# Kernel optimization log

Measured on AMD Instinct MI355X. Metric: run time of the kernel, lower is better.

The kernel has to match this reference:

```python
import numpy as np
import jax
import jax.numpy as jnp
from jax import lax


D_MODEL = 1024
BATCH = 8
SEQ = 4096
DEPTH = 4

EPS = 1e-6
ROPE_THETA = 10000.0
NEG = -1e30
TINY = 1e-30
Q_BLOCK = 128

NSA_HEADS = 8
NSA_KV_GROUPS = 2
NSA_HEAD_DIM = 64
CMP_BLOCK = 32
CMP_STRIDE = 16
CMP_HIDDEN = 4 * NSA_HEAD_DIM
SLC_BLOCK = 64
SLC_TOPK = 16
N_LOCAL_FORCED = 2
FORCE_BONUS = 1e4
SLC_Q_BLOCK = 64
WINDOW = 512

MLA_HEADS = 8
MLA_Q_LORA = 256
MLA_KV_LORA = 128
MLA_NOPE = 64
MLA_ROPE = 32
MLA_V = 64

D_FF = 4 * D_MODEL

NSA_Q_COLS = NSA_HEADS * NSA_HEAD_DIM
NSA_KV_COLS = 2 * NSA_KV_GROUPS * NSA_HEAD_DIM
NSA_GATE_COLS = 3 * NSA_HEADS
IN_SPLITS = (NSA_Q_COLS, NSA_KV_COLS, NSA_KV_COLS, NSA_KV_COLS, NSA_GATE_COLS,
             MLA_Q_LORA, MLA_KV_LORA, MLA_ROPE, D_MODEL, D_MODEL)
IN_COLS = sum(IN_SPLITS)


def rms_norm(x, g):
    xf = x.astype(jnp.float32)
    y = xf * lax.rsqrt(jnp.mean(xf * xf, axis=-1, keepdims=True) + EPS)
    return (y * g.astype(jnp.float32)).astype(x.dtype)


def rope(x, pos):
    d = x.shape[-1]
    inv = ROPE_THETA ** (-jnp.arange(0, d, 2, dtype=jnp.float32) / d)
    ang = pos.astype(jnp.float32)[:, None] * inv[None, :]
    cos, sin = jnp.cos(ang), jnp.sin(ang)
    x1, x2 = jnp.split(x.astype(jnp.float32), 2, axis=-1)
    out = jnp.concatenate([x1 * cos - x2 * sin, x1 * sin + x2 * cos], axis=-1)
    return out.astype(x.dtype)


def masked_softmax(s, mask):
    sf = jnp.where(mask, s.astype(jnp.float32), NEG)
    m = jnp.max(sf, axis=-1, keepdims=True)
    e = jnp.where(mask, jnp.exp(sf - m), 0.0)
    p = e / jnp.maximum(jnp.sum(e, axis=-1, keepdims=True), TINY)
    return p.astype(s.dtype)


def split_cols(t):
    offsets = np.cumsum(np.array(IN_SPLITS))[:-1].tolist()
    return jnp.split(t, offsets, axis=-1)


def overlap_matrix(n_cmp, n_slc):
    start = np.arange(n_cmp) * CMP_STRIDE
    sel = np.arange(n_slc) * SLC_BLOCK
    lo = np.maximum(start[:, None], sel[None, :])
    hi = np.minimum(start[:, None] + CMP_BLOCK, sel[None, :] + SLC_BLOCK)
    return (np.clip(hi - lo, 0, None) / CMP_BLOCK).astype(np.float32)


_gather_bg = jax.vmap(jax.vmap(lambda t, i: t[i]))


def nsa_attention(q_flat, kv_cmp, kv_slc, kv_win, gate_logits, cmp_pe, cmp_w1, cmp_w2, pos):
    B, S, _ = q_flat.shape
    G, R, hd = NSA_KV_GROUPS, NSA_HEADS // NSA_KV_GROUPS, NSA_HEAD_DIM
    scale = hd ** -0.5
    q = rope(q_flat.reshape(B, S, G, R, hd).transpose(0, 2, 3, 1, 4), pos)

    def split_kv(kv):
        a = kv.reshape(B, S, 2, G, hd).transpose(2, 0, 3, 1, 4)
        return rope(a[0], pos), a[1]

    k_c, v_c = split_kv(kv_cmp)
    k_s, v_s = split_kv(kv_slc)
    k_w, v_w = split_kv(kv_win)

    n_cmp = (S - CMP_BLOCK) // CMP_STRIDE + 1
    blk_idx = jnp.arange(n_cmp)[:, None] * CMP_STRIDE + jnp.arange(CMP_BLOCK)[None, :]

    def compress(t, j):
        tb = t[:, :, blk_idx] + cmp_pe[j]
        h = jax.nn.silu(tb.reshape(B, G, n_cmp, CMP_BLOCK * hd) @ cmp_w1[j])
        return h @ cmp_w2[j]

    kc = compress(k_c, 0)
    vc = compress(v_c, 1)
    cmp_end = jnp.arange(n_cmp) * CMP_STRIDE + CMP_BLOCK - 1
    cmp_mask = cmp_end[None, :] <= pos[:, None]
    s_cmp = jnp.einsum('bgrsd,bgnd->bgrsn', q, kc) * scale
    p_cmp = masked_softmax(s_cmp, cmp_mask)
    o_cmp = jnp.einsum('bgrsn,bgnd->bgrsd', p_cmp, vc)

    n_slc = S // SLC_BLOCK
    k_top = min(SLC_TOPK, n_slc)
    ov = jnp.asarray(overlap_matrix(n_cmp, n_slc))
    imp = jnp.einsum('bgrsn,nj->bgsj', p_cmp.astype(jnp.float32), ov)
    blk = jnp.arange(n_slc)[None, :]
    cur = (pos // SLC_BLOCK)[:, None]
    causal = blk <= cur
    forced = (blk == 0) | ((cur - blk >= 0) & (cur - blk < N_LOCAL_FORCED))
    score = jnp.where(causal, imp + jnp.where(forced, FORCE_BONUS, 0.0), NEG)
    vals, sel_idx = lax.top_k(score, k_top)
    sel_ok = vals > 0.5 * NEG

    QS = SLC_Q_BLOCK
    nq = S // QS
    qc = jnp.moveaxis(q.reshape(B, G, R, nq, QS, hd), 3, 0)
    ic = jnp.moveaxis(sel_idx.reshape(B, G, nq, QS, k_top), 2, 0)
    okc = jnp.moveaxis(sel_ok.reshape(B, G, nq, QS, k_top), 2, 0)
    pc = pos.reshape(nq, QS)

    def slc_block(args):
        qb, ib, okb, tb = args
        tok = (ib[..., None] * SLC_BLOCK + jnp.arange(SLC_BLOCK)).reshape(
            ib.shape[:-1] + (ib.shape[-1] * SLC_BLOCK,))
        kg = _gather_bg(k_s, tok)
        vg = _gather_bg(v_s, tok)
        mask = jnp.repeat(okb, SLC_BLOCK, axis=-1) & (tok <= tb[:, None])
        s = jnp.einsum('bgrqd,bgqtd->bgrqt', qb, kg) * scale
        p = masked_softmax(s, mask[:, :, None])
        return jnp.einsum('bgrqt,bgqtd->bgrqd', p, vg)

    o_slc = lax.map(slc_block, (qc, ic, okc, pc))
    o_slc = jnp.moveaxis(o_slc, 0, 3).reshape(B, G, R, S, hd)

    nb = S // Q_BLOCK
    pad = ((0, 0), (0, 0), (WINDOW, 0), (0, 0))
    band = jnp.arange(nb)[:, None] * Q_BLOCK + jnp.arange(Q_BLOCK + WINDOW)[None, :]
    kband = jnp.moveaxis(jnp.pad(k_w, pad)[:, :, band], 2, 0)
    vband = jnp.moveaxis(jnp.pad(v_w, pad)[:, :, band], 2, 0)
    kpos = band - WINDOW
    qw = jnp.moveaxis(q.reshape(B, G, R, nb, Q_BLOCK, hd), 3, 0)
    pw = pos.reshape(nb, Q_BLOCK)

    def win_block(args):
        qb, kb, vb, tq, tk = args
        diff = tq[:, None] - tk[None, :]
        mask = (tk[None, :] >= 0) & (diff >= 0) & (diff < WINDOW)
        s = jnp.einsum('bgrqd,bgkd->bgrqk', qb, kb) * scale
        p = masked_softmax(s, mask)
        return jnp.einsum('bgrqk,bgkd->bgrqd', p, vb)

    o_win = lax.map(win_block, (qw, kband, vband, pw, kpos))
    o_win = jnp.moveaxis(o_win, 0, 3).reshape(B, G, R, S, hd)

    g = jax.nn.sigmoid(gate_logits).reshape(B, S, 3, G, R).transpose(2, 0, 3, 4, 1)[..., None]
    o = g[0] * o_cmp + g[1] * o_slc + g[2] * o_win
    return o.transpose(0, 3, 1, 2, 4).reshape(B, S, NSA_HEADS * hd)


def mla_attention(cq, ckv, k_rope_raw, q_norm, kv_norm, w_uq, w_ukv, pos):
    B, S, _ = cq.shape
    H = MLA_HEADS
    dq = MLA_NOPE + MLA_ROPE
    q = (rms_norm(cq, q_norm) @ w_uq).reshape(B, S, H, dq).transpose(0, 2, 1, 3)
    q = jnp.concatenate([q[..., :MLA_NOPE], rope(q[..., MLA_NOPE:], pos)], axis=-1)
    kv = (rms_norm(ckv, kv_norm) @ w_ukv).reshape(B, S, H, MLA_NOPE + MLA_V).transpose(0, 2, 1, 3)
    k_nope, v = kv[..., :MLA_NOPE], kv[..., MLA_NOPE:]
    k_pe = rope(k_rope_raw[:, None], pos)
    k = jnp.concatenate([k_nope, jnp.broadcast_to(k_pe, (B, H, S, MLA_ROPE))], axis=-1)
    scale = dq ** -0.5
    nb = S // Q_BLOCK
    qc = jnp.moveaxis(q.reshape(B, H, nb, Q_BLOCK, dq), 2, 0)
    pc = pos.reshape(nb, Q_BLOCK)

    def blk(args):
        qb, tq = args
        s = jnp.einsum('bhqd,bhkd->bhqk', qb, k) * scale
        p = masked_softmax(s, tq[:, None] >= pos[None, :])
        return jnp.einsum('bhqk,bhkd->bhqd', p, v)

    o = jnp.moveaxis(lax.map(blk, (qc, pc)), 0, 2).reshape(B, H, S, MLA_V)
    return o.transpose(0, 2, 1, 3).reshape(B, S, H * MLA_V)


def setup_inputs(seed: int = 0) -> dict:
    key = jax.random.key(seed)
    ks = jax.random.split(key, 20)
    L = DEPTH
    hd = NSA_HEAD_DIM

    def nrm(k, shape, scale):
        return jax.random.normal(k, shape, jnp.float32) * scale

    def gain(k, shape):
        return 1.0 + nrm(k, shape, 0.02)

    return {
        'x': nrm(ks[0], (BATCH, SEQ, D_MODEL), 1.0),
        'attn_norm': gain(ks[1], (L, D_MODEL)),
        'w_in': nrm(ks[2], (L, D_MODEL, IN_COLS), D_MODEL ** -0.5),
        'cmp_pe': nrm(ks[3], (L, 2, CMP_BLOCK, hd), 0.1),
        'cmp_w1': nrm(ks[4], (L, 2, CMP_BLOCK * hd, CMP_HIDDEN), (CMP_BLOCK * hd) ** -0.5),
        'cmp_w2': nrm(ks[5], (L, 2, CMP_HIDDEN, hd), CMP_HIDDEN ** -0.5),
        'nsa_w_o': nrm(ks[6], (L, NSA_Q_COLS, D_MODEL), NSA_Q_COLS ** -0.5),
        'mla_q_norm': gain(ks[7], (L, MLA_Q_LORA)),
        'mla_kv_norm': gain(ks[8], (L, MLA_KV_LORA)),
        'mla_w_uq': nrm(ks[9], (L, MLA_Q_LORA, MLA_HEADS * (MLA_NOPE + MLA_ROPE)), MLA_Q_LORA ** -0.5),
        'mla_w_ukv': nrm(ks[10], (L, MLA_KV_LORA, MLA_HEADS * (MLA_NOPE + MLA_V)), MLA_KV_LORA ** -0.5),
        'mla_w_o': nrm(ks[11], (L, MLA_HEADS * MLA_V, D_MODEL), (MLA_HEADS * MLA_V) ** -0.5),
        'w_out': nrm(ks[12], (L, D_MODEL, D_MODEL), D_MODEL ** -0.5),
        'mlp_norm': gain(ks[13], (L, D_MODEL)),
        'w_up': nrm(ks[14], (L, D_MODEL, D_FF), D_MODEL ** -0.5),
        'w_down': nrm(ks[15], (L, D_FF, D_MODEL), D_FF ** -0.5),
        'final_norm': gain(ks[16], (D_MODEL,)),
    }


def reference(x, attn_norm, w_in, cmp_pe, cmp_w1, cmp_w2, nsa_w_o, mla_q_norm, mla_kv_norm,
              mla_w_uq, mla_w_ukv, mla_w_o, w_out, mlp_norm, w_up, w_down, final_norm):
    S = x.shape[1]
    pos = jnp.arange(S, dtype=jnp.int32)
    for l in range(DEPTH):
        xn = rms_norm(x, attn_norm[l])
        (nsa_q, kv_c, kv_s, kv_w, nsa_g, cq, ckv, k_rope_raw,
         gate_a, gate_b) = split_cols(xn @ w_in[l])
        o_a = nsa_attention(nsa_q, kv_c, kv_s, kv_w, nsa_g, cmp_pe[l], cmp_w1[l], cmp_w2[l], pos)
        o_b = mla_attention(cq, ckv, k_rope_raw, mla_q_norm[l], mla_kv_norm[l],
                            mla_w_uq[l], mla_w_ukv[l], pos)
        merged = (jax.nn.sigmoid(gate_a) * (o_a @ nsa_w_o[l])
                  + jax.nn.sigmoid(gate_b) * (o_b @ mla_w_o[l]))
        x = x + merged @ w_out[l]
        hn = rms_norm(x, mlp_norm[l])
        x = x + jnp.square(jax.nn.relu(hn @ w_up[l])) @ w_down[l]
    return rms_norm(x, final_norm)
```

## Files before the change

### kernel.hip

```cpp
#include <hip/hip_runtime.h>
#include <hip/hip_cooperative_groups.h>
#include <cstdio>
#include <cstdint>
namespace cg = cooperative_groups;

#ifndef EXP_NOATTN
#define EXP_NOATTN 0
#endif
#ifndef ATT_STATIC
#define ATT_STATIC 0
#endif
#ifndef EXP_ATT
#define EXP_ATT 0
#endif
#ifndef DUP_MASK
#define DUP_MASK 0
#endif
#ifndef MK_MULTI
#define MK_MULTI 0
#endif

#define LAS __attribute__((address_space(3)))
#define DI __device__ __forceinline__
typedef unsigned short bf16_t;
typedef short bf16x8 __attribute__((ext_vector_type(8)));
typedef float f32x4 __attribute__((ext_vector_type(4)));
typedef float f32x2 __attribute__((ext_vector_type(2)));
typedef float f32x16 __attribute__((ext_vector_type(16)));
typedef unsigned u32x4 __attribute__((ext_vector_type(4)));
typedef unsigned u32x2 __attribute__((ext_vector_type(2)));
typedef __bf16 bf16v2 __attribute__((ext_vector_type(2)));

DI unsigned pk2(float lo, float hi) { f32x2 v = {lo, hi}; return __builtin_bit_cast(unsigned, __builtin_convertvector(v, bf16v2)); }
DI bf16_t f2bf(float x) { return (bf16_t)(pk2(x, 0.f) & 0xffffu); }
DI float bflo(unsigned w) { return __uint_as_float(w << 16); }
DI float bfhi(unsigned w) { return __uint_as_float(w & 0xffff0000u); }
DI float sigmoidf_(float x) { return 1.f / (1.f + __expf(-x)); }
DI float ex2(float x) { return __builtin_amdgcn_exp2f(x); }
DI int my_tid() { int t = threadIdx.x; asm volatile("" : "+v"(t)); return t; }

constexpr int NB = 8, S = 4096, D = 1024, NL = 4, M = NB * S, FF = 4096;
constexpr int NIN = 3840;
constexpr int IN_COLS = 3768;
constexpr float EPS = 1e-6f;
constexpr float LOG2E = 1.4426950408889634f;

constexpr size_t MiB = 1u << 20;
constexpr size_t WS_CTL = 0;
constexpr size_t WS_BAR = 16384;
constexpr size_t WS_CB1 = 4096;
constexpr size_t WS_RSQ = 65536;
constexpr size_t WS_RSKV = 65536 + 131072;
constexpr size_t WS_CS64 = 1 * MiB;
constexpr size_t WS_CS32 = 2 * MiB;
constexpr size_t WS_WIN = 3 * MiB;
constexpr size_t WS_W1T = WS_WIN + (size_t)NIN * 1024 * 2;
constexpr size_t WS_W2T = WS_W1T + 2 * MiB;
constexpr size_t WS_WOAB = WS_W2T + 256 * 1024;
constexpr size_t WS_WUQ = WS_WOAB + 2 * MiB;
constexpr size_t WS_WUKV = WS_WUQ + 384 * 1024;
constexpr size_t WS_WOUT = 16 * MiB;
constexpr size_t WS_WUP = 18 * MiB;
constexpr size_t WS_WDN = 26 * MiB;
constexpr size_t WS_XN = 34 * MiB;
constexpr size_t WS_GA = 98 * MiB;
constexpr size_t WS_GB = 162 * MiB;
constexpr size_t WS_QN = 226 * MiB;
constexpr size_t WS_KCV = 258 * MiB;
constexpr size_t WS_KS = 274 * MiB, WS_KW = 282 * MiB, WS_VST = 290 * MiB, WS_VWT = 298 * MiB;
constexpr size_t WS_CQ = 306 * MiB, WS_T6 = 322 * MiB, WS_KPE = 338 * MiB, WS_GN = 340 * MiB;
constexpr size_t WS_QM = 343 * MiB, WS_KM = 391 * MiB, WS_VMT = 423 * MiB, WS_HC = 455 * MiB;
constexpr size_t WS_KCMP = 459 * MiB, WS_VCMPT = WS_KCMP + 512 * 1024;
constexpr size_t WS_MG = 226 * MiB;
constexpr size_t WS_HF = 98 * MiB;
constexpr size_t WS_PQ = 460 * MiB;
constexpr size_t WS_PKV = 461 * MiB;
constexpr size_t WS_END = 462 * MiB;
static_assert(WS_WUKV + 512 * 1024 <= WS_WOUT, "ws map");

constexpr int LDS_BYTES = 147456;
constexpr int MISC_OFF = 131072;
constexpr int AT_K = 0, AT_V = 13312, AT_BUF = 22528  , AT_IMP = 45056, AT_SEL = 61440, AT_LIST = 61952, AT_CNT = 62208, AT_ACC = 65536;

namespace pg8 {
constexpr int BM = 256, BK = 64, HALF = 128, HTB = HALF * BK * 2, NXCD = 8, WGM = 8;
__host__ __device__ __forceinline__ int lds_byte(int r, int c) { const int st = (r >> 4) * 2 + (c >> 5), rr = r & 15, cc = c & 31, ob = rr * 64 + cc * 2; return st * 1024 + (ob ^ (((ob >> 9) & 1) << 5)); }
__host__ __device__ __forceinline__ void stage_rc(int b, int& R, int& C) { const int st = b / 1024, sb = b % 1024, swz = sb ^ (((sb >> 9) & 1) << 5); R = (st >> 1) * 16 + swz / 64; C = (st & 1) * 32 + (swz % 64) / 2; }
__host__ __device__ __forceinline__ int perm32(int rho) { const int n = rho >> 4, i = rho & 15; return 8 * (i >> 2) + 4 * n + (i & 3); }

struct Unit { int pm, pn; };
struct Gemm { const bf16_t* A; const bf16_t* Bt; int lda; int K; };

struct StaticOrder {
    int nM, nN, nwg, G, c;
    __device__ void init(int M_, int N_, int G_, int c_) { nM = M_ / BM; nN = N_ / BM; nwg = nM * nN; G = G_; c = c_; }
    __device__ bool next(int i, Unit& u) const {
        const long L = (long)i * G + c; if (L >= nwg) return false;
        int wgid = (int)L; { const int q = nwg / NXCD, r = nwg % NXCD, xcd = wgid % NXCD, off = wgid / NXCD; wgid = (xcd < r ? xcd * (q + 1) : r * (q + 1) + (xcd - r) * q) + off; }
        const int nig = WGM * nN, gid = wgid / nig, fm = gid * WGM, gsz = (nM - fm) < WGM ? (nM - fm) : WGM;
        u.pm = fm + ((wgid % nig) % gsz); u.pn = (wgid % nig) / gsz; return true;
    }
};
struct CmpOrder {
    int G, c;
    __device__ bool next(int i, Unit& u) const { const int L = i * G + c; if (L >= 32) return false; u.pm = L; u.pn = L >> 4; return true; }
};

template <class Epi, class Sched>
__device__ __forceinline__ void gemm_phase(LAS unsigned char* lds, const Gemm g, const Sched& S, const Epi& E) {
    const int tid = my_tid(), wid = __builtin_amdgcn_readfirstlane(tid >> 6), lane = tid & 63, wr = wid >> 2, wc = wid & 3, fr = lane & 15, fq = lane >> 4;
    const int K = g.K, nt = K / BK, lda = g.lda;
    unsigned voffA, voffB;
    { int R, C; stage_rc(tid * 16, R, C); const int Rb = (R & ~31) + perm32(R & 31);
        voffA = (unsigned)(R * lda + C) * 2u; voffB = (unsigned)(Rb * K + C) * 2u; }
    const size_t qvoffA = (size_t)64 * lda * 2, qvoffB = (size_t)64 * K * 2;
    const size_t kstep = (size_t)(BK * 2);
    const size_t hstepA = (size_t)HALF * lda * 2, hstepB = (size_t)HALF * K * 2;
    const size_t tstepA = 2 * hstepA, tstepB = 2 * hstepB;
    const unsigned ldsw = (unsigned)wid * 1024u;
    const int aoff = lds_byte(wr * 64 + fr, fq * 8), boff = lds_byte(wc * 32 + fr, fq * 8);
#define PG8_SA(b, h) (((b) * 2 + (h)) * HTB)
#define PG8_SB(b, h) ((4 + (b) * 2 + (h)) * HTB)
#define PG8_STAGE(bufoff, gbase, voff) do { _Pragma("unroll") for (int _i = 0; _i < 2; ++_i) \
        __builtin_amdgcn_global_load_lds((const unsigned*)((const char*)(gbase) + (size_t)_i * q##voff + (voff)), (LAS unsigned*)(lds + (bufoff) + ldsw + _i * 8192), 16, 0, 0); } while (0)
#define PG8_LDA(dst, b, h) do { _Pragma("unroll") for (int m = 0; m < 4; ++m) _Pragma("unroll") for (int k = 0; k < 2; ++k) dst[m][k] = *(const LAS bf16x8*)(lds + PG8_SA(b, h) + aoff + m * 2048 + k * 1024); } while (0)
#define PG8_LDB(dst, b, h) do { _Pragma("unroll") for (int n = 0; n < 2; ++n) _Pragma("unroll") for (int k = 0; k < 2; ++k) dst[n][k] = *(const LAS bf16x8*)(lds + PG8_SB(b, h) + boff + n * 2048 + k * 1024); } while (0)
#define PG8_MMA(ai, bj, At, Bt) do { __builtin_amdgcn_s_setprio(1); _Pragma("unroll") for (int m = 0; m < 4; ++m) _Pragma("unroll") for (int n = 0; n < 2; ++n) _Pragma("unroll") for (int k = 0; k < 2; ++k) \
        acc[ai][bj][m][n] = __builtin_amdgcn_mfma_f32_16x16x32_bf16(Bt[n][k], At[m][k], acc[ai][bj][m][n], 0, 0, 0); __builtin_amdgcn_s_setprio(0); } while (0)
#define PG8_WAIT_V(n) asm volatile("s_waitcnt vmcnt(" #n ")" ::: "memory")
#define PG8_WAIT_L(n) asm volatile("s_waitcnt lgkmcnt(" #n ")" ::: "memory")
#define PG8_BAR __builtin_amdgcn_s_barrier()
#define PG8_SCHED __builtin_amdgcn_sched_barrier(0)
    Unit cur, nxt; int ui = 0;
    if (!S.next(0, cur)) return;
    f32x4 acc[2][2][4][2];
#pragma unroll
    for (int a = 0; a < 2; ++a)
#pragma unroll
        for (int b = 0; b < 2; ++b)
#pragma unroll
            for (int m = 0; m < 4; ++m)
#pragma unroll
                for (int n = 0; n < 2; ++n) acc[a][b][m][n] = (f32x4){0.f, 0.f, 0.f, 0.f};
    bf16x8 At[4][2], B0[2][2], B1[2][2];
    const char* cA = (const char*)g.A + (size_t)cur.pm * tstepA; const char* cB = (const char*)g.Bt + (size_t)cur.pn * tstepB;
    PG8_STAGE(PG8_SB(0, 0), cB, voffB); PG8_STAGE(PG8_SB(0, 1), cB + hstepB, voffB); PG8_STAGE(PG8_SA(0, 0), cA, voffA); PG8_STAGE(PG8_SA(0, 1), cA + hstepA, voffA);
    if (wr == 1) PG8_BAR;
    PG8_WAIT_V(2); PG8_BAR;
    PG8_STAGE(PG8_SB(1, 0), cB + kstep, voffB); PG8_STAGE(PG8_SA(1, 0), cA + kstep, voffA); PG8_STAGE(PG8_SB(1, 1), cB + hstepB + kstep, voffB);
    PG8_WAIT_V(6); PG8_BAR;
    for (;;) {
        const bool has_next = S.next(ui + 1, nxt);
        const char* nA = has_next ? (const char*)g.A + (size_t)nxt.pm * tstepA : cA; const char* nB = has_next ? (const char*)g.Bt + (size_t)nxt.pn * tstepB : cB;
        for (int t = 0; t < nt; t += 2) {
            const bool last = (t == nt - 2);
            const char* a1 = cA + (size_t)(t + 1) * kstep;
            const char* a2 = last ? nA : cA + (size_t)(t + 2) * kstep; const char* b2 = last ? nB : cB + (size_t)(t + 2) * kstep;
            const char* a3 = a2 + kstep; const char* b3 = b2 + kstep;
            PG8_LDB(B0, 0, 0); PG8_LDB(B1, 0, 1); PG8_SCHED; PG8_LDA(At, 0, 0); PG8_STAGE(PG8_SA(1, 1), a1 + hstepA, voffA);
            PG8_WAIT_V(8); PG8_WAIT_L(0); PG8_BAR; PG8_MMA(0, 0, At, B0); PG8_MMA(0, 1, At, B1); PG8_BAR; PG8_SCHED;
            PG8_LDA(At, 0, 1); PG8_STAGE(PG8_SB(0, 0), b2, voffB); PG8_STAGE(PG8_SB(0, 1), b2 + hstepB, voffB); PG8_STAGE(PG8_SA(0, 0), a2, voffA);
            PG8_WAIT_V(8); PG8_WAIT_L(0); PG8_BAR; PG8_MMA(1, 0, At, B0); PG8_MMA(1, 1, At, B1); PG8_BAR; PG8_SCHED;
            PG8_LDB(B0, 1, 0); PG8_LDB(B1, 1, 1); PG8_SCHED; PG8_LDA(At, 1, 0); PG8_STAGE(PG8_SA(0, 1), a2 + hstepA, voffA);
            PG8_WAIT_V(8); PG8_WAIT_L(0); PG8_BAR; PG8_MMA(0, 0, At, B0); PG8_MMA(0, 1, At, B1); PG8_BAR; PG8_SCHED;
            PG8_LDA(At, 1, 1); PG8_STAGE(PG8_SB(1, 0), b3, voffB); PG8_STAGE(PG8_SB(1, 1), b3 + hstepB, voffB); PG8_STAGE(PG8_SA(1, 0), a3, voffA);
            PG8_WAIT_V(8); PG8_WAIT_L(0); PG8_BAR; PG8_MMA(1, 0, At, B0); PG8_MMA(1, 1, At, B1); PG8_BAR; PG8_SCHED;
        }
        if (wr == 0) PG8_BAR;
        E(acc, cur, wr, wc, fr, fq);
        if (!has_next) break;
#pragma unroll
        for (int a = 0; a < 2; ++a)
#pragma unroll
            for (int b = 0; b < 2; ++b)
#pragma unroll
                for (int m = 0; m < 4; ++m)
#pragma unroll
                    for (int n = 0; n < 2; ++n) acc[a][b][m][n] = (f32x4){0.f, 0.f, 0.f, 0.f};
        cur = nxt; cA = nA; cB = nB; ++ui;
        if (wr == 1) PG8_BAR;
    }
    PG8_WAIT_V(0);
    PG8_BAR;
#undef PG8_SA
#undef PG8_SB
#undef PG8_STAGE
#undef PG8_LDA
#undef PG8_LDB
#undef PG8_MMA
#undef PG8_WAIT_V
#undef PG8_WAIT_L
#undef PG8_BAR
#undef PG8_SCHED
}
}
using pg8::Unit;

DI void store8(bf16_t* p, const float (&v)[8]) { u32x4 w = {pk2(v[0], v[1]), pk2(v[2], v[3]), pk2(v[4], v[5]), pk2(v[6], v[7])}; *(u32x4*)p = w; }
DI void rope8(float (&v)[8], const f32x2* cs) {
    const f32x4 c0 = *(const f32x4*)cs, c1 = *(const f32x4*)(cs + 2);
    const float co[4] = {c0[0], c0[2], c1[0], c1[2]}, si[4] = {c0[1], c0[3], c1[1], c1[3]};
#pragma unroll
    for (int k = 0; k < 4; ++k) { const float a = v[2 * k], b = v[2 * k + 1]; v[2 * k] = a * co[k] - b * si[k]; v[2 * k + 1] = a * si[k] + b * co[k]; }
}
DI float sumsq_fq(const float (&v)[8]) {
    float s = 0.f;
#pragma unroll
    for (int e = 0; e < 8; ++e) s += v[e] * v[e];
    s += __shfl_xor(s, 16); s += __shfl_xor(s, 32); return s;
}

template <class Impl> struct EpiWrap : Impl {
    static constexpr bool MID = false;
    DI void operator()(const f32x4 (&acc)[2][2][4][2], const Unit& u, int wr, int wc, int, int) const {
        const int t2 = my_tid(), fr = t2 & 15, fq = (t2 >> 4) & 3;
#pragma unroll
        for (int ai = 0; ai < 2; ++ai)
#pragma unroll
            for (int m = 0; m < 4; ++m)
#pragma unroll
                for (int bj = 0; bj < 2; ++bj) {
                    const f32x4 a0 = acc[ai][bj][m][0], a1 = acc[ai][bj][m][1];
                    float v[8] = {a0[0], a0[1], a0[2], a0[3], a1[0], a1[1], a1[2], a1[3]};
                    this->chunk(u.pm * 256 + ai * 128 + wr * 64 + m * 16 + fr, u.pn, bj * 128 + wc * 32 + 8 * fq, v);
                }
    }
};

#define WSP(T, off) ((T*)(ws + (off)))
struct EpiInImpl {
    unsigned char* ws;
    DI void chunk(int row, int pn, int cc, float (&v)[8]) const {
        const int pos = row & (S - 1), b = row >> 12;
        bf16_t* const QN = WSP(bf16_t, WS_QN); bf16_t* const KCV = WSP(bf16_t, WS_KCV); bf16_t* const CQ = WSP(bf16_t, WS_CQ); bf16_t* const T6 = WSP(bf16_t, WS_T6);
        bf16_t* const KPE = WSP(bf16_t, WS_KPE); float* const GN = WSP(float, WS_GN); float* const PQ = WSP(float, WS_PQ); float* const PKV = WSP(float, WS_PKV);
        const f32x2* const CS64 = WSP(const f32x2, WS_CS64); const f32x2* const CS32 = WSP(const f32x2, WS_CS32);
        if (pn < 2) {
            rope8(v, CS64 + pos * 32 + ((cc & 63) >> 1));
            store8(QN + (size_t)row * 512 + pn * 256 + cc, v);
        } else if (pn < 5) {
            const int kv = cc >> 7, g = (cc >> 6) & 1, p = cc & 63, bg = b * 2 + g;
            if (kv == 0) {
                rope8(v, CS64 + pos * 32 + (p >> 1));
                bf16_t* dst = WSP(bf16_t, pn == 2 ? WS_KCV : (pn == 3 ? WS_KS : WS_KW));
                store8(dst + ((size_t)bg * S + pos) * 64 + p, v);
            } else if (pn == 2) {
                store8(KCV + ((size_t)(16 + bg) * S + pos) * 64 + p, v);
            } else {
                bf16_t* dst = WSP(bf16_t, pn == 3 ? WS_VST : WS_VWT);
#pragma unroll
                for (int e = 0; e < 8; ++e) dst[((size_t)bg * 64 + p + e) * S + pos] = f2bf(v[e]);
            }
        } else if (pn == 5) {
            store8(CQ + (size_t)row * 256 + cc, v);
            const float s = sumsq_fq(v);
            if ((threadIdx.x & 48) == 0) PQ[(size_t)row * 8 + (cc >> 5)] = s;
        } else if (pn == 6) {
            store8(T6 + (size_t)row * 256 + cc, v);
            if (cc < 128) {
                const float s = sumsq_fq(v);
                if ((threadIdx.x & 48) == 0) PKV[(size_t)row * 4 + (cc >> 5)] = s;
            } else if (cc < 160) {
                rope8(v, CS32 + pos * 16 + ((cc - 128) >> 1));
                store8(KPE + (size_t)row * 32 + (cc - 128), v);
            } else if (cc < 184) {
#pragma unroll
                for (int e = 0; e < 8; ++e) GN[(size_t)row * 24 + (cc - 160) + e] = sigmoidf_(v[e]);
            }
        } else {
#pragma unroll
            for (int e = 0; e < 8; ++e) v[e] = sigmoidf_(v[e]);
            if (pn < 11) store8(WSP(bf16_t, WS_GA) + (size_t)row * 1024 + (pn - 7) * 256 + cc, v);
            else store8(WSP(bf16_t, WS_GB) + (size_t)row * 1024 + (pn - 11) * 256 + cc, v);
        }
    }
};
struct EpiC1Impl {
    unsigned char* ws;
    DI void chunk(int row, int pn, int cc, float (&v)[8]) const {
        bf16_t* const HC = WSP(bf16_t, WS_HC); const float* const CB1 = WSP(const float, WS_CB1);
        const f32x4 b0 = *(const f32x4*)(CB1 + pn * 256 + cc), b1 = *(const f32x4*)(CB1 + pn * 256 + cc + 4);
        const float bb[8] = {b0[0], b0[1], b0[2], b0[3], b1[0], b1[1], b1[2], b1[3]};
#pragma unroll
        for (int e = 0; e < 8; ++e) { const float x = v[e] + bb[e]; v[e] = x / (1.f + __expf(-x)); }
        store8(HC + (size_t)row * 256 + cc, v);
    }
};
struct EpiC2Impl {
    unsigned char* ws;
    DI void chunk(int row, int pn, int cc, float (&v)[8]) const {
        if (cc >= 64) return;
        bf16_t* const KCMP = WSP(bf16_t, WS_KCMP); bf16_t* const VCMPT = WSP(bf16_t, WS_VCMPT);
        const int bg = (row >> 8) & 15, n = row & 255;
        if (n == 255) {
#pragma unroll
            for (int e = 0; e < 8; ++e) v[e] = 0.f;
        }
        if (pn == 0) store8(KCMP + ((size_t)bg * 256 + n) * 64 + cc, v);
        else {
#pragma unroll
            for (int e = 0; e < 8; ++e) VCMPT[((size_t)bg * 64 + cc + e) * 256 + n] = f2bf(v[e]);
        }
    }
};
struct EpiUQImpl {
    unsigned char* ws;
    DI void chunk(int row, int pn, int cc, float (&v)[8]) const {
        bf16_t* const QM = WSP(bf16_t, WS_QM); const float* const PQ = WSP(const float, WS_PQ); const f32x2* const CS32 = WSP(const f32x2, WS_CS32);
        const int c = pn * 256 + cc, hh = c / 96, c96 = c - hh * 96, pos = row & (S - 1);
        const f32x4 p0 = *(const f32x4*)(PQ + (size_t)row * 8), p1 = *(const f32x4*)(PQ + (size_t)row * 8 + 4);
        const float rstd = rsqrtf((((p0[0] + p0[1]) + (p0[2] + p0[3])) + ((p1[0] + p1[1]) + (p1[2] + p1[3]))) * (1.f / 256.f) + EPS);
#pragma unroll
        for (int e = 0; e < 8; ++e) v[e] *= rstd;
        if (c96 >= 64) rope8(v, CS32 + pos * 16 + ((c96 - 64) >> 1));
        store8(QM + (size_t)row * 768 + c, v);
    }
};
struct EpiUKVImpl {
    unsigned char* ws;
    DI void chunk(int row, int pn, int cc, float (&v)[8]) const {
        bf16_t* const KM = WSP(bf16_t, WS_KM); bf16_t* const VMT = WSP(bf16_t, WS_VMT); const float* const PKV = WSP(const float, WS_PKV);
        const int c = pn * 256 + cc, hh = c >> 7, c128 = c & 127, pos = row & (S - 1), b = row >> 12;
        const f32x4 p0 = *(const f32x4*)(PKV + (size_t)row * 4);
        const float rstd = rsqrtf(((p0[0] + p0[1]) + (p0[2] + p0[3])) * (1.f / 128.f) + EPS);
#pragma unroll
        for (int e = 0; e < 8; ++e) v[e] *= rstd;
        if (c128 < 64) store8(KM + ((size_t)(b * 8 + hh) * S + pos) * 64 + c128, v);
        else {
#pragma unroll
            for (int e = 0; e < 8; ++e) VMT[((size_t)(b * 8 + hh) * 64 + (c128 - 64) + e) * S + pos] = f2bf(v[e]);
        }
    }
};
struct EpiD2Impl {
    const float* xin; float* X;
    DI void chunk(int row, int pn, int cc, float (&v)[8]) const {
        const size_t o = (size_t)row * 1024 + pn * 256 + cc;
        const f32x4 x0 = *(const f32x4*)(xin + o), x1 = *(const f32x4*)(xin + o + 4);
        *(f32x4*)(X + o) = (f32x4){x0[0] + v[0], x0[1] + v[1], x0[2] + v[2], x0[3] + v[3]};
        *(f32x4*)(X + o + 4) = (f32x4){x1[0] + v[4], x1[1] + v[5], x1[2] + v[6], x1[3] + v[7]};
    }
};
struct EpiUpImpl {
    unsigned char* ws;
    DI void chunk(int row, int pn, int cc, float (&v)[8]) const {
        bf16_t* const HF = WSP(bf16_t, WS_HF);
#pragma unroll
        for (int e = 0; e < 8; ++e) { const float r = fmaxf(v[e], 0.f); v[e] = r * r; }
        store8(HF + (size_t)row * FF + pn * 256 + cc, v);
    }
};
struct EpiD1aImpl {
    unsigned char* ws;
    DI void chunk(int row, int pn, int cc, float (&v)[8]) const {
        const size_t o = (size_t)row * 1024 + pn * 256 + cc;
        const u32x4 a = *(const u32x4*)(WSP(const bf16_t, WS_GA) + o);
        v[0] *= bflo(a[0]); v[1] *= bfhi(a[0]); v[2] *= bflo(a[1]); v[3] *= bfhi(a[1]); v[4] *= bflo(a[2]); v[5] *= bfhi(a[2]); v[6] *= bflo(a[3]); v[7] *= bfhi(a[3]);
        store8(WSP(bf16_t, WS_MG) + o, v);
    }
};
struct EpiD1bImpl {
    unsigned char* ws;
    DI void chunk(int row, int pn, int cc, float (&v)[8]) const {
        const size_t o = (size_t)row * 1024 + pn * 256 + cc;
        const u32x4 b = *(const u32x4*)(WSP(const bf16_t, WS_GB) + o), g = *(const u32x4*)(WSP(const bf16_t, WS_MG) + o);
        v[0] = bflo(g[0]) + v[0] * bflo(b[0]); v[1] = bfhi(g[0]) + v[1] * bfhi(b[0]); v[2] = bflo(g[1]) + v[2] * bflo(b[1]); v[3] = bfhi(g[1]) + v[3] * bfhi(b[1]);
        v[4] = bflo(g[2]) + v[4] * bflo(b[2]); v[5] = bfhi(g[2]) + v[5] * bfhi(b[2]); v[6] = bflo(g[3]) + v[6] * bflo(b[3]); v[7] = bfhi(g[3]) + v[7] * bfhi(b[3]);
        store8(WSP(bf16_t, WS_MG) + o, v);
    }
};

#define MFMA32(a, b, c) __builtin_amdgcn_mfma_f32_32x32x16_bf16((a), (b), (c), 0, 0, 0)

template <int DQK> DI void qk_tile(const LAS unsigned char* sK, const bf16x8 (&qf)[DQK / 16], f32x16 (&s)[2], int lane) {
    constexpr int KSTR = DQK * 2 + 16;
    const int r = lane & 31, h = lane >> 5;
    const int rp = (r & 0x13) | ((r & 4) << 1) | ((r & 8) >> 1);
#pragma unroll
    for (int kt = 0; kt < 2; ++kt) {
        f32x16 a;
#pragma unroll
        for (int i = 0; i < 16; ++i) a[i] = 0.f;
#pragma unroll
        for (int ks = 0; ks < DQK / 16; ++ks) {
            const bf16x8 kf = *(const LAS bf16x8*)(sK + (32 * kt + rp) * KSTR + ks * 32 + h * 16);
            a = MFMA32(kf, qf[ks], a);
        }
        s[kt] = a;
    }
}

template <bool LANEOFF> DI void pv_step(const f32x16 (&s)[2], const LAS unsigned char* sV, unsigned keep, f32x16 (&o)[2], int lane) {
    const int h = lane >> 5, r = lane & 31;
#pragma unroll
    for (int kt = 0; kt < 2; ++kt)
#pragma unroll
        for (int s2 = 0; s2 < 2; ++s2) {
            u32x4 pw = {pk2(s[kt][8 * s2 + 0], s[kt][8 * s2 + 1]), pk2(s[kt][8 * s2 + 2], s[kt][8 * s2 + 3]),
                        pk2(s[kt][8 * s2 + 4], s[kt][8 * s2 + 5]), pk2(s[kt][8 * s2 + 6], s[kt][8 * s2 + 7])};
            if constexpr (LANEOFF) { pw[0] &= keep; pw[1] &= keep; pw[2] &= keep; pw[3] &= keep; }
            const bf16x8 pb = __builtin_bit_cast(bf16x8, pw);
#pragma unroll
            for (int dt = 0; dt < 2; ++dt) {
                const bf16x8 va = *(const LAS bf16x8*)(sV + (32 * dt + r) * 144 + (32 * kt + 16 * s2 + 8 * h) * 2);
                o[dt] = MFMA32(va, pb, o[dt]);
            }
        }
}
template <class Mask> DI void softmax_masked(f32x16 (&s)[2], int tile, const Mask& mask, float c, float& m, float& l, f32x16 (&o)[2], int lane) {
    const int h = lane >> 5;
    float mx = -1e30f;
#pragma unroll
    for (int kt = 0; kt < 2; ++kt)
#pragma unroll
        for (int reg = 0; reg < 16; ++reg) {
            const int key = 32 * kt + (reg & 7) + 8 * h + 16 * (reg >> 3);
            const float x = mask(tile, key) ? s[kt][reg] : -1e30f;
            s[kt][reg] = x; mx = fmaxf(mx, x);
        }
    mx = fmaxf(mx, __shfl_xor(mx, 32));
    const float mn = fmaxf(m, mx), alpha = ex2((m - mn) * c), nmc = -mn * c;
    m = mn;
    float sum = 0.f;
#pragma unroll
    for (int kt = 0; kt < 2; ++kt)
#pragma unroll
        for (int reg = 0; reg < 16; ++reg) {
            const float x = s[kt][reg];
            const float p = (x > -5e29f) ? ex2(__builtin_fmaf(x, c, nmc)) : 0.f;
            s[kt][reg] = p; sum += p;
        }
    l = l * alpha + sum;
    o[0] *= alpha; o[1] *= alpha;
}
template <bool LANEOFF> DI void softmax_full(f32x16 (&s)[2], bool lane_on, float c, float& m, float& l, f32x16 (&o)[2]) {
    float mx0 = fmaxf(s[0][0], s[1][0]), mx1 = fmaxf(s[0][1], s[1][1]);
#pragma unroll
    for (int reg = 2; reg < 16; reg += 2) { mx0 = fmaxf(mx0, fmaxf(s[0][reg], s[1][reg])); mx1 = fmaxf(mx1, fmaxf(s[0][reg + 1], s[1][reg + 1])); }
    float mx = fmaxf(mx0, mx1);
    mx = fmaxf(mx, __shfl_xor(mx, 32));
    if constexpr (LANEOFF) mx = lane_on ? mx : -1e30f;
    const float mn = fmaxf(m, mx);
    if (__any(mn > m)) { const float alpha = ex2((m - mn) * c); l *= alpha; o[0] *= alpha; o[1] *= alpha; }
    m = mn;
    const float nmc = -mn * c;
    float sum0 = 0.f, sum1 = 0.f;
#pragma unroll
    for (int kt = 0; kt < 2; ++kt)
#pragma unroll
        for (int reg = 0; reg < 16; reg += 2) {
            const float p0 = ex2(__builtin_fmaf(s[kt][reg], c, nmc)), p1 = ex2(__builtin_fmaf(s[kt][reg + 1], c, nmc));
            s[kt][reg] = p0; s[kt][reg + 1] = p1; sum0 += p0; sum1 += p1;
        }
    float sum = sum0 + sum1;
    if constexpr (LANEOFF) sum = lane_on ? sum : 0.f;
    l += sum;
}

template <int DQK, bool LANEOFF, class TileOf, class Mask, class Skip>
DI void attn_run(LAS unsigned char* lds, const bf16_t* Kg, const bf16_t* Kpe, const bf16_t* Vg, int ldv, int ntiles,
                 const TileOf& tile_of, const Mask& mask, const Skip& skip, float c, const bf16x8 (&qf)[DQK / 16], float& m, float& l, f32x16 (&o)[2]) {
    constexpr int KSTR = DQK * 2 + 16;
    const int tid = my_tid(), lane = tid & 63;
    const int krow = tid >> 3, kch = tid & 7, prow = (tid >> 2) & 63, pch = tid & 3;
    u32x4 kreg = {0, 0, 0, 0}, vreg = {0, 0, 0, 0}, preg = {0, 0, 0, 0};
    __syncthreads();
    if (ntiles > 0) {
        const int t = tile_of(0);
        kreg = *(const u32x4*)(Kg + ((size_t)(t * 64 + krow)) * 64 + kch * 8);
        vreg = *(const u32x4*)(Vg + (size_t)krow * ldv + t * 64 + kch * 8);
        if constexpr (DQK == 96) { if (tid < 256) preg = *(const u32x4*)(Kpe + ((size_t)(t * 64 + prow)) * 32 + pch * 8); }
        *(LAS u32x4*)(lds + AT_K + krow * KSTR + kch * 16) = kreg;
        *(LAS u32x4*)(lds + AT_V + krow * 144 + kch * 16) = vreg;
        if constexpr (DQK == 96) { if (tid < 256) *(LAS u32x4*)(lds + AT_K + prow * KSTR + 128 + pch * 16) = preg; }
    }
    __syncthreads();
    for (int i = 0; i < ntiles; ++i) {
        const int t = tile_of(i);
        const int cb = (i & 1) * AT_BUF, nb = AT_BUF - cb;
        const bool more = i + 1 < ntiles;
        if (more) {
            const int t2 = tile_of(i + 1);
            kreg = *(const u32x4*)(Kg + ((size_t)(t2 * 64 + krow)) * 64 + kch * 8);
            vreg = *(const u32x4*)(Vg + (size_t)krow * ldv + t2 * 64 + kch * 8);
            if constexpr (DQK == 96) { if (tid < 256) preg = *(const u32x4*)(Kpe + ((size_t)(t2 * 64 + prow)) * 32 + pch * 8); }
        }
        if (!skip(t)) {
            f32x16 s[2];
            qk_tile<DQK>(lds + AT_K + cb, qf, s, lane);
            if (mask.full(t)) {
                const bool on = mask.lane_on(t);
                softmax_full<LANEOFF>(s, on, c, m, l, o);
                pv_step<LANEOFF>(s, lds + AT_V + cb, on ? 0xffffffffu : 0u, o, lane);
            } else {
                softmax_masked(s, t, mask, c, m, l, o, lane);
                pv_step<false>(s, lds + AT_V + cb, 0xffffffffu, o, lane);
            }
        }
        if (more) {
            *(LAS u32x4*)(lds + AT_K + nb + krow * KSTR + kch * 16) = kreg;
            *(LAS u32x4*)(lds + AT_V + nb + krow * 144 + kch * 16) = vreg;
            if constexpr (DQK == 96) { if (tid < 256) *(LAS u32x4*)(lds + AT_K + nb + prow * KSTR + 128 + pch * 16) = preg; }
        }
        __syncthreads();
    }
}

struct TileId { DI int operator()(int i) const { return i; } };
struct TileOff { int off; DI int operator()(int i) const { return off + i; } };
struct TileList { const LAS int* lst; DI int operator()(int i) const { return lst[i]; } };
struct NoSkip { DI bool operator()(int) const { return false; } };
struct SkipAbove { int tmax; DI bool operator()(int t) const { return t * 64 > tmax; } };
struct MaskCmp { int tq;
    DI bool operator()(int t, int key) const { return 16 * (64 * t + key) + 31 <= tq; }
    DI bool full(int) const { return false; } DI bool lane_on(int) const { return true; } };
struct MaskSlc { int tq; unsigned lo, hi; int qt;
    DI bool bit(int t) const { return ((t < 32 ? (lo >> t) : (hi >> (t - 32))) & 1u) != 0u; }
    DI bool operator()(int t, int key) const { return bit(t) && (64 * t + key <= tq); }
    DI bool full(int t) const { return t < qt; } DI bool lane_on(int t) const { return bit(t); } };
struct MaskWin { int tq, tq0w;
    DI bool operator()(int t, int key) const { const int d = tq - (64 * t + key); return d >= 0 && d < 512; }
    DI bool full(int t) const { return (64 * t + 63 <= tq0w) && (tq0w + 31 - 64 * t <= 511); } DI bool lane_on(int) const { return true; } };
struct MaskCausal { int tq, tq0w;
    DI bool operator()(int t, int key) const { return 64 * t + key <= tq; }
    DI bool full(int t) const { return 64 * t + 63 <= tq0w; } DI bool lane_on(int) const { return true; } };

struct Bufs {
    const bf16_t *QN, *KS, *KW, *VST, *VWT, *KCMP, *VCMPT, *QM, *KM, *KPE, *VMT; const float* GN; bf16_t* OAB;
};

DI void zero16(f32x16& v) {
#pragma unroll
    for (int i = 0; i < 16; ++i) v[i] = 0.f;
}

DI void nsa_unit(const Bufs& B, LAS unsigned char* lds, int b, int g, int qt) {
    const int tid = my_tid(), lane = tid & 63, w = __builtin_amdgcn_readfirstlane(tid >> 6), r = w >> 1, hh = lane >> 5;
    const int qs = (w & 1) * 32 + (lane & 31), bg = b * 2 + g, tq = qt * 64 + qs, head = g * 4 + r;
    const size_t row = (size_t)b * S + tq;
    LAS unsigned* sImp = (LAS unsigned*)(lds + AT_IMP);
    LAS unsigned* sSel = (LAS unsigned*)(lds + AT_SEL);
    LAS int* sList = (LAS int*)(lds + AT_LIST);
    LAS int* sCnt = (LAS int*)(lds + AT_CNT);
    bf16x8 qf[4];
#pragma unroll
    for (int ks = 0; ks < 4; ++ks) qf[ks] = *(const bf16x8*)(B.QN + row * 512 + head * 64 + ks * 16 + hh * 8);
    for (int i = tid; i < 4096; i += 512) sImp[i] = 0u;
    const float c = 0.125f * LOG2E;
    const f32x4 gt = {B.GN[row * 24 + head], B.GN[row * 24 + 8 + head], B.GN[row * 24 + 16 + head], 0.f};
    LAS float* stash = (LAS float*)(lds + AT_ACC + w * 8192) + lane;
    float m, l; f32x16 o[2];
    const int nct = (4 * qt + 2) / 64 + 1;
    m = -1e30f; l = 0.f; zero16(o[0]); zero16(o[1]);
    attn_run<64, false>(lds, B.KCMP + (size_t)bg * 256 * 64, nullptr, B.VCMPT + (size_t)bg * 64 * 256, 256, nct, TileId{}, MaskCmp{tq}, NoSkip{}, c, qf, m, l, o);
    const float nmc = -m * c;
    float inv;
    { const float lt = l + __shfl_xor(l, 32); inv = lt > 0.f ? 1.f / lt : 0.f; }
#pragma unroll
    for (int dt = 0; dt < 2; ++dt)
#pragma unroll
        for (int e = 0; e < 16; ++e) stash[(dt * 16 + e) * 64] = o[dt][e] * (inv * gt[0]);
    for (int ct = 0; ct < nct; ++ct) {
        __syncthreads();
        { const int krow = tid >> 3, kch = tid & 7;
          *(LAS u32x4*)(lds + AT_K + krow * 144 + kch * 16) = *(const u32x4*)(B.KCMP + ((size_t)bg * 256 + ct * 64 + krow) * 64 + kch * 8); }
        __syncthreads();
        f32x16 s[2];
        qk_tile<64>(lds + AT_K, qf, s, lane);
#pragma unroll
        for (int kt = 0; kt < 2; ++kt)
#pragma unroll
            for (int a = 0; a < 4; ++a) {
                float pv[4];
#pragma unroll
                for (int bb = 0; bb < 4; ++bb) {
                    const int reg = 4 * a + bb;
                    const int n = 64 * ct + 32 * kt + (reg & 7) + 8 * hh + 16 * (reg >> 3);
                    pv[bb] = (16 * n + 31 <= tq) ? ex2(__builtin_fmaf(s[kt][reg], c, nmc)) * inv : 0.f;
                }
                const int j = 16 * ct + 8 * kt + (a & 1) + 2 * hh + 4 * (a >> 1);
                const float carry = 0.5f * pv[3], direct = (pv[0] + pv[1]) + (pv[2] + carry);
                if (direct > 0.f) __hip_atomic_fetch_add(sImp + qs * 64 + j, (unsigned)(direct * 268435456.f + 0.5f), __ATOMIC_RELAXED, __HIP_MEMORY_SCOPE_WORKGROUP);
                if (carry > 0.f && j < 63) __hip_atomic_fetch_add(sImp + qs * 64 + j + 1, (unsigned)(carry * 268435456.f + 0.5f), __ATOMIC_RELAXED, __HIP_MEMORY_SCOPE_WORKGROUP);
            }
    }
    __syncthreads();
    {
        const int q = tid >> 3, sub = tid & 7;
        unsigned bits = 0;
        if (qt < 16) {
#pragma unroll
            for (int k = 0; k < 8; ++k) if (sub * 8 + k <= qt) bits |= 1u << k;
        } else {
            unsigned v[8]; int cnt[8];
#pragma unroll
            for (int k = 0; k < 8; ++k) { v[k] = sImp[q * 64 + sub * 8 + k]; cnt[k] = 0; }
            for (int jp = 1; jp <= qt - 2; ++jp) {
                const unsigned vp = sImp[q * 64 + jp];
#pragma unroll
                for (int k = 0; k < 8; ++k) cnt[k] += (vp > v[k] || (vp == v[k] && jp < sub * 8 + k)) ? 1 : 0;
            }
#pragma unroll
            for (int k = 0; k < 8; ++k) {
                const int j = sub * 8 + k;
                const bool forced = (j == 0) || (j == qt) || (j == qt - 1), cand = (j >= 1) && (j <= qt - 2);
                if (forced || (cand && cnt[k] < 13)) bits |= 1u << k;
            }
        }
        unsigned lo = sub < 4 ? bits << (sub * 8) : 0u, hi = sub >= 4 ? bits << ((sub - 4) * 8) : 0u;
        lo |= __shfl_xor(lo, 1); hi |= __shfl_xor(hi, 1); lo |= __shfl_xor(lo, 2); hi |= __shfl_xor(hi, 2); lo |= __shfl_xor(lo, 4); hi |= __shfl_xor(hi, 4);
        if (sub == 0) { sSel[q * 2] = lo; sSel[q * 2 + 1] = hi; }
    }
    __syncthreads();
    if (w == 0) {
        unsigned lo = sSel[lane * 2], hi = sSel[lane * 2 + 1];
#pragma unroll
        for (int x = 1; x < 64; x <<= 1) { lo |= __shfl_xor(lo, x); hi |= __shfl_xor(hi, x); }
        if (lane == 0) {
            int n = 0;
            for (int j = 0; j <= qt; ++j) { const unsigned bit = j < 32 ? (lo >> j) : (hi >> (j - 32)); if (bit & 1u) sList[n++] = j; }
            *sCnt = n;
        }
    }
    __syncthreads();
    {
        const int nsel = *sCnt;
        const unsigned lo = sSel[qs * 2], hi = sSel[qs * 2 + 1];
        m = -1e30f; l = 0.f; zero16(o[0]); zero16(o[1]);
        attn_run<64, true>(lds, B.KS + (size_t)bg * S * 64, nullptr, B.VST + (size_t)bg * 64 * S, S, nsel, TileList{sList}, MaskSlc{tq, lo, hi, qt}, NoSkip{}, c, qf, m, l, o);
        const float lt = l + __shfl_xor(l, 32); const float iv = (lt > 0.f ? 1.f / lt : 0.f) * gt[1];
#pragma unroll
        for (int dt = 0; dt < 2; ++dt)
#pragma unroll
            for (int e = 0; e < 16; ++e) stash[(dt * 16 + e) * 64] += o[dt][e] * iv;
    }
    {
        const int t0 = qt >= 8 ? qt - 8 : 0;
        m = -1e30f; l = 0.f; zero16(o[0]); zero16(o[1]);
        attn_run<64, false>(lds, B.KW + (size_t)bg * S * 64, nullptr, B.VWT + (size_t)bg * 64 * S, S, qt - t0 + 1, TileOff{t0}, MaskWin{tq, qt * 64 + (w & 1) * 32}, NoSkip{}, c, qf, m, l, o);
        const float lt = l + __shfl_xor(l, 32); const float iv = (lt > 0.f ? 1.f / lt : 0.f) * gt[2];
#pragma unroll
        for (int dt = 0; dt < 2; ++dt)
#pragma unroll
            for (int e = 0; e < 16; ++e) o[dt][e] = stash[(dt * 16 + e) * 64] + o[dt][e] * iv;
    }
    bf16_t* orow = B.OAB + row * 1024 + head * 64;
#pragma unroll
    for (int dt = 0; dt < 2; ++dt)
#pragma unroll
        for (int a = 0; a < 4; ++a) {
            u32x2 w2 = {pk2(o[dt][4 * a], o[dt][4 * a + 1]), pk2(o[dt][4 * a + 2], o[dt][4 * a + 3])};
            *(u32x2*)(orow + 32 * dt + 8 * a + 4 * hh) = w2;
        }
}

DI void mla_unit(const Bufs& B, LAS unsigned char* lds, int b, int h, int qb) {
    const int tid = my_tid(), lane = tid & 63, w = __builtin_amdgcn_readfirstlane(tid >> 6), hh = lane >> 5;
    const int tq = qb * 256 + w * 32 + (lane & 31);
    const size_t row = (size_t)b * S + tq;
    bf16x8 qf[6];
#pragma unroll
    for (int ks = 0; ks < 6; ++ks) qf[ks] = *(const bf16x8*)(B.QM + row * 768 + h * 96 + ks * 16 + hh * 8);
    const float c = 0.10206207261596575f * LOG2E;
    float m = -1e30f, l = 0.f; f32x16 o[2]; zero16(o[0]); zero16(o[1]);
    attn_run<96, false>(lds, B.KM + (size_t)(b * 8 + h) * S * 64, B.KPE + (size_t)b * S * 32, B.VMT + (size_t)(b * 8 + h) * 64 * S, S, 4 * (qb + 1),
                 TileId{}, MaskCausal{tq, qb * 256 + w * 32}, SkipAbove{qb * 256 + w * 32 + 31}, c, qf, m, l, o);
    const float lt = l + __shfl_xor(l, 32); const float iv = lt > 0.f ? 1.f / lt : 0.f;
    bf16_t* orow = B.OAB + row * 1024 + 512 + h * 64;
#pragma unroll
    for (int dt = 0; dt < 2; ++dt)
#pragma unroll
        for (int a = 0; a < 4; ++a) {
            u32x2 w2 = {pk2(o[dt][4 * a] * iv, o[dt][4 * a + 1] * iv), pk2(o[dt][4 * a + 2] * iv, o[dt][4 * a + 3] * iv)};
            *(u32x2*)(orow + 32 * dt + 8 * a + 4 * hh) = w2;
        }
}

DI void attn_phase(const Bufs& B, LAS unsigned char* lds, unsigned* counter) {
    LAS int* sUnit = (LAS int*)(lds + MISC_OFF); int it_ = 0; (void)sUnit; (void)it_; (void)counter;
    for (;;) {
#if ATT_STATIC
        __syncthreads();
        const int u = (int)blockIdx.x + 256 * it_; ++it_;
        if (u >= 2048) break;
#else
        __syncthreads();
        if (threadIdx.x == 0) *sUnit = (int)atomicAdd(counter, 1u);
        __syncthreads();
        const int u = *sUnit;
        if (u >= 2048) break;
#endif
        const int i = u >> 1;
        if ((u & 1) == 0) {
#if EXP_ATT == 2
            { const int b = (i & 63) >> 3, h = i & 7, qb = 15 - (i >> 6);
              for (int e = threadIdx.x; e < 2048; e += 512) *(u32x4*)(B.OAB + ((size_t)b * S + qb * 256 + (e >> 3)) * 1024 + 512 + h * 64 + (e & 7) * 8) = (u32x4){0x3c003c00u, 0x3c003c00u, 0x3c003c00u, 0x3c003c00u}; }
#else
            mla_unit(B, lds, (i & 63) >> 3, i & 7, 15 - (i >> 6));
#endif
        } else {
#if EXP_ATT == 1
            { const int b = (i & 15) >> 1, g = i & 1, qt = 63 - (i >> 4);
              for (int e = threadIdx.x; e < 2048; e += 512) *(u32x4*)(B.OAB + ((size_t)b * S + qt * 64 + (e >> 5)) * 1024 + g * 256 + (e & 31) * 8) = (u32x4){0x3c003c00u, 0x3c003c00u, 0x3c003c00u, 0x3c003c00u}; }
#else
            nsa_unit(B, lds, (i & 15) >> 1, i & 1, 63 - (i >> 4));
#endif
        }
    }
}

DI float wave_sum(float v) {
#pragma unroll
    for (int o = 1; o < 64; o <<= 1) v += __shfl_xor(v, o);
    return v;
}
DI void norm_rows_bf16(const float* x, const float* g, bf16_t* xn) {
    const int tid_ = my_tid(), lane = tid_ & 63, gw = blockIdx.x * 8 + (tid_ >> 6), ngw = gridDim.x * 8;
    f32x4 gv[4];
#pragma unroll
    for (int j = 0; j < 4; ++j) gv[j] = ((const f32x4*)g)[lane + 64 * j];
    for (int r = gw; r < M; r += ngw) {
        const f32x4* xr = (const f32x4*)(x + (size_t)r * D) + lane;
        f32x4 v[4]; float s = 0.f;
#pragma unroll
        for (int j = 0; j < 4; ++j) { v[j] = xr[64 * j]; s += (v[j][0] * v[j][0] + v[j][1] * v[j][1]) + (v[j][2] * v[j][2] + v[j][3] * v[j][3]); }
        const float rstd = rsqrtf(wave_sum(s) * (1.f / D) + EPS);
        u32x2* o8 = (u32x2*)(xn + (size_t)r * D) + lane;
#pragma unroll
        for (int j = 0; j < 4; ++j) o8[64 * j] = (u32x2){pk2(v[j][0] * rstd * gv[j][0], v[j][1] * rstd * gv[j][1]), pk2(v[j][2] * rstd * gv[j][2], v[j][3] * rstd * gv[j][3])};
    }
}
DI void norm_rows_f32_inplace(float* x, const float* g) {
    const int tid_ = my_tid(), lane = tid_ & 63, gw = blockIdx.x * 8 + (tid_ >> 6), ngw = gridDim.x * 8;
    f32x4 gv[4];
#pragma unroll
    for (int j = 0; j < 4; ++j) gv[j] = ((const f32x4*)g)[lane + 64 * j];
    for (int r = gw; r < M; r += ngw) {
        f32x4* xr = (f32x4*)(x + (size_t)r * D) + lane;
        f32x4 v[4]; float s = 0.f;
#pragma unroll
        for (int j = 0; j < 4; ++j) { v[j] = xr[64 * j]; s += (v[j][0] * v[j][0] + v[j][1] * v[j][1]) + (v[j][2] * v[j][2] + v[j][3] * v[j][3]); }
        const float rstd = rsqrtf(wave_sum(s) * (1.f / D) + EPS);
#pragma unroll
        for (int j = 0; j < 4; ++j) xr[64 * j] = (f32x4){v[j][0] * rstd * gv[j][0], v[j][1] * rstd * gv[j][1], v[j][2] * rstd * gv[j][2], v[j][3] * rstd * gv[j][3]};
    }
}

DI int perm64(int p) { return (p >> 1) + 32 * (p & 1); }
DI int perm32r(int p) { return (p >> 1) + 16 * (p & 1); }
DI int map_in(int c) {
    if (c < 512) return (c & ~63) + perm64(c & 63);
    if (c < 1280) { const int t = (c - 512) >> 8, cc = (c - 512) & 255, kv = cc >> 7, g = (cc >> 6) & 1, p = cc & 63; return 512 + t * 256 + kv * 128 + g * 64 + (kv == 0 ? perm64(p) : p); }
    if (c < 1536) return 1304 + (c - 1280);
    if (c < 1792) { const int cc = c - 1536; if (cc < 128) return 1560 + cc; if (cc < 160) return 1688 + perm32r(cc - 128); if (cc < 184) return 1280 + (cc - 160); return -1; }
    if (c < 2816) return 1720 + (c - 1792);
    return 2744 + (c - 2816);
}
struct Wts {
    const float *w_in, *cmp_pe, *cmp_w1, *cmp_w2, *nsa_w_o, *q_norm, *kv_norm, *w_uq, *w_ukv, *mla_w_o, *w_out, *w_up, *w_down;
};
template <int JOB> DI float prep_get(const Wts& W, int n, int k) {
    if constexpr (JOB == 0) { const int c = map_in(n); return c >= 0 ? W.w_in[(size_t)k * IN_COLS + c] : 0.f; }
    if constexpr (JOB == 1) { const int j = n >> 8, h = n & 255, lp = k >> 6, p = k & 63, d = j == 0 ? perm64(p) : p; return W.cmp_w1[((size_t)j * 2048 + lp * 64 + d) * 256 + h]; }
    if constexpr (JOB == 2) { const int j = n >> 8, np = n & 255; return np < 64 ? W.cmp_w2[((size_t)j * 256 + k) * 64 + (j == 0 ? perm64(np) : np)] : 0.f; }
    if constexpr (JOB == 3) { return n < 1024 ? W.nsa_w_o[(size_t)k * 1024 + n] : W.mla_w_o[(size_t)k * 1024 + (n - 1024)]; }
    if constexpr (JOB == 4) { const int hh = n / 96, c = n - hh * 96; const int sc = c < 64 ? n : hh * 96 + 64 + perm32r(c - 64); return W.q_norm[k] * W.w_uq[(size_t)k * 768 + sc]; }
    if constexpr (JOB == 5) { return k < 128 ? W.kv_norm[k] * W.w_ukv[(size_t)k * 1024 + n] : 0.f; }
    if constexpr (JOB == 6) { return W.w_out[(size_t)k * 1024 + n]; }
    if constexpr (JOB == 7) { return W.w_up[(size_t)k * 4096 + n]; }
    if constexpr (JOB == 8) { return W.w_down[(size_t)k * 1024 + n]; }
    return 0.f;
}
template <int JOB> DI void prep_tile(const Wts& W, LAS float* scr, bf16_t* dst, int ldd, int n0, int k0) {
    const int tid = my_tid();
#pragma unroll
    for (int it = 0; it < 8; ++it) { const int kk = it * 8 + (tid >> 6), nn = tid & 63; scr[kk * 65 + nn] = prep_get<JOB>(W, n0 + nn, k0 + kk); }
    __syncthreads();
    { const int n = tid >> 3, kc = tid & 7; const LAS float* s = scr + (kc * 8) * 65 + n;
      u32x4 o = {pk2(s[0], s[65]), pk2(s[130], s[195]), pk2(s[260], s[325]), pk2(s[390], s[455])};
      *(u32x4*)(dst + (size_t)(n0 + n) * ldd + k0 + kc * 8) = o; }
    __syncthreads();
}
DI void prep_phase(const Wts& W, unsigned char* ws, LAS unsigned char* lds, int layer) {
    LAS float* scr = (LAS float*)lds;
    const int tid = my_tid();
    constexpr int T0 = 960, T1 = T0 + 256, T2 = T1 + 32, T3 = T2 + 256, T4 = T3 + 48, T5 = T4 + 64, T6_ = T5 + 256, T7 = T6_ + 1024, T8 = T7 + 1024, TB = T8 + 8;
    for (int job = blockIdx.x; job < TB; job += gridDim.x) {
        int r = job;
        if (r < T0) { prep_tile<0>(W, scr, (bf16_t*)(ws + WS_WIN), 1024, (r >> 4) * 64, (r & 15) * 64); continue; }
        if (r < T1) { r -= T0; prep_tile<1>(W, scr, (bf16_t*)(ws + WS_W1T), 2048, (r >> 5) * 64, (r & 31) * 64); continue; }
        if (r < T2) { r -= T1; prep_tile<2>(W, scr, (bf16_t*)(ws + WS_W2T), 256, (r >> 2) * 64, (r & 3) * 64); continue; }
        if (r < T3) { r -= T2; prep_tile<3>(W, scr, (bf16_t*)(ws + WS_WOAB), 512, (r >> 3) * 64, (r & 7) * 64); continue; }
        if (r < T4) { r -= T3; prep_tile<4>(W, scr, (bf16_t*)(ws + WS_WUQ), 256, (r >> 2) * 64, (r & 3) * 64); continue; }
        if (r < T5) { r -= T4; prep_tile<5>(W, scr, (bf16_t*)(ws + WS_WUKV), 256, (r >> 2) * 64, (r & 3) * 64); continue; }
        if (r < T6_) { r -= T5; prep_tile<6>(W, scr, (bf16_t*)(ws + WS_WOUT), 1024, (r >> 4) * 64, (r & 15) * 64); continue; }
        if (r < T7) { r -= T6_; prep_tile<7>(W, scr, (bf16_t*)(ws + WS_WUP), 1024, (r >> 4) * 64, (r & 15) * 64); continue; }
        if (r < T8) { r -= T7; prep_tile<8>(W, scr, (bf16_t*)(ws + WS_WDN), 4096, (r >> 6) * 64, (r & 63) * 64); continue; }
        {
            r -= T8; const int j = r >> 2, hc = r & 3, kk = tid >> 6, hx = tid & 63, h = hc * 64 + hx;
            float a = 0.f;
            for (int i = 0; i < 256; ++i) { const int k = kk + 8 * i; a += W.cmp_pe[j * 2048 + k] * W.cmp_w1[((size_t)j * 2048 + k) * 256 + h]; }
            scr[kk * 64 + hx] = a;
            __syncthreads();
            if (tid < 64) { float s = 0.f; for (int q = 0; q < 8; ++q) s += scr[q * 64 + tid]; ((float*)(ws + WS_CB1))[j * 256 + hc * 64 + tid] = s; }
            __syncthreads();
        }
    }
    if (layer == 0) {
        f32x2* cs64 = (f32x2*)(ws + WS_CS64); f32x2* cs32 = (f32x2*)(ws + WS_CS32);
        for (int idx = blockIdx.x * 512 + tid; idx < S * 48; idx += gridDim.x * 512) {
            int pos, i; float inv;
            if (idx < S * 32) { pos = idx >> 5; i = idx & 31; inv = (float)exp2(-(double)i * (13.287712379549449 / 32.0)); }
            else { const int e = idx - S * 32; pos = e >> 4; i = e & 15; inv = (float)exp2(-(double)i * (13.287712379549449 / 16.0)); }
            const float ang = (float)pos * inv;
            const double rev = (double)ang * 0.15915494309189535; const float fr = (float)(rev - floor(rev));
            const f32x2 v = {__builtin_amdgcn_cosf(fr), __builtin_amdgcn_sinf(fr)};
            if (idx < S * 32) cs64[idx] = v; else cs32[idx - S * 32] = v;
        }
    }
}

struct Params { const float* in[17]; float* out; unsigned char* ws; int ph_lo, ph_hi; };
typedef const __attribute__((address_space(4))) unsigned char* kaptr_t;
DI const float* karg_ptr(int byte_off) { kaptr_t ka = (kaptr_t)__builtin_amdgcn_kernarg_segment_ptr(); asm volatile("" : "+s"(ka)); return *(const float* const __attribute__((address_space(4)))*)(ka + byte_off); }
#define KIN(i) karg_ptr(8 * (i))

DI void grid_barrier_cg(cg::grid_group& grid) {
    asm volatile("s_waitcnt vmcnt(0) lgkmcnt(0)" ::: "memory");
    __syncthreads();
    if (threadIdx.x < 64) asm volatile("buffer_wbl2 sc1\n\ts_waitcnt vmcnt(0)" ::: "memory");
    __syncthreads();
    grid.sync();
    asm volatile("buffer_inv sc1\n\ts_waitcnt vmcnt(0)" ::: "memory");
}

#define XB_TMO      128
#define XB_XCNT(j)  (256  + 64 * (j))
#define XB_XSUB(j)  (1280 + 64 * (j))
#define XB_XGEN(j)  (2304 + 64 * (j))
#define XB_TOP      3328
#define XB_TOPGEN   3392
#define XCD_BAR_WORDS 3456
#define XB_SPIN_CAP (1u << 18)
DI unsigned xb_ld(unsigned* p)              { return __hip_atomic_load(p, __ATOMIC_RELAXED, __HIP_MEMORY_SCOPE_AGENT); }
DI unsigned xb_add(unsigned* p, unsigned v) { return __hip_atomic_fetch_add(p, v, __ATOMIC_RELAXED, __HIP_MEMORY_SCOPE_AGENT); }
DI unsigned xb_xcc_id() { return (unsigned)__builtin_amdgcn_s_getreg((3 << 11) | 20) & 0xFu; }
#define XB_SPIN(cond, bar) do { unsigned _sp = 0; while (cond) { __builtin_amdgcn_s_sleep(1); \
    if ((++_sp & 255u) == 0u) { if (xb_ld(&(bar)[XB_TMO])) break; if (_sp > XB_SPIN_CAP) { atomicAdd(&(bar)[XB_TMO], 1u); break; } } } } while (0)
DI void xcd_barrier_complete(unsigned* bar, unsigned x, unsigned& nloc, unsigned& nx) {
    const unsigned G = gridDim.x * gridDim.y * gridDim.z;
    unsigned sum, cnt, mine, sp = 0u;
    for (;;) {
        sum = 0u; cnt = 0u; mine = 0u;
#pragma unroll
        for (unsigned j = 0; j < 16; ++j) { const unsigned c = xb_ld(&bar[XB_XCNT(j)]); sum += c; cnt += (c > 0u) ? 1u : 0u; mine = (j == x) ? c : mine; }
        if (sum == G) break;
        __builtin_amdgcn_s_sleep(1);
        if ((++sp & 255u) == 0u) { if (xb_ld(&bar[XB_TMO])) break; if (sp > XB_SPIN_CAP) { atomicAdd(&bar[XB_TMO], 1u); break; } }
    }
    nloc = mine > 0u ? mine : 1u; nx = cnt > 0u ? cnt : 1u;
}
DI void xcd_barrier(unsigned* bar, volatile LAS unsigned* st) {
    asm volatile("s_waitcnt vmcnt(0)" ::: "memory");
    __syncthreads();
    if (threadIdx.x == 0) {
        const unsigned x = xb_xcc_id();
        __builtin_amdgcn_s_waitcnt(0);
        unsigned nloc = st[0], nx = st[1];
        if (nloc == 0u) { xcd_barrier_complete(bar, x, nloc, nx); st[0] = nloc; st[1] = nx; }
        const unsigned old = xb_add(&bar[XB_XSUB(x)], 1u);
        const unsigned gen = old / nloc;
        if (old + 1u == (gen + 1u) * nloc) {
            __builtin_amdgcn_fence(__ATOMIC_RELEASE, "agent");
            asm volatile("s_waitcnt vmcnt(0)" ::: "memory");
            const unsigned og = xb_add(&bar[XB_TOP], 1u);
            const unsigned tg = og / nx;
            if (og + 1u == (tg + 1u) * nx) xb_add(&bar[XB_TOPGEN], 1u);
            else XB_SPIN(xb_ld(&bar[XB_TOPGEN]) == tg, bar);
            __builtin_amdgcn_fence(__ATOMIC_ACQUIRE, "agent");
            xb_add(&bar[XB_XGEN(x)], 1u);
            asm volatile("s_waitcnt vmcnt(0)" ::: "memory");
        } else {
            XB_SPIN(xb_ld(&bar[XB_XGEN(x)]) == gen, bar);
            __builtin_amdgcn_fence(__ATOMIC_ACQUIRE, "agent");
            asm volatile("s_waitcnt vmcnt(0)" ::: "memory");
        }
    }
    __syncthreads();
}
DI void grid_barrier(cg::grid_group& grid, LAS unsigned char* lds, bool first) {
    unsigned* bar = (unsigned*)((unsigned char*)karg_ptr(144) + WS_BAR);
    if (first) {
        grid_barrier_cg(grid);
        if (threadIdx.x == 0) (void)xb_add(&bar[XB_XCNT(xb_xcc_id())], 1u);
    } else {
        xcd_barrier(bar, (volatile LAS unsigned*)(lds + MISC_OFF + 64));
    }
}

#define PH_IN(k) (lo <= (k) && (k) < hi)
#define PH_SEAM(k) do { if (PH_IN(k) && PH_IN((k) + 1)) grid_barrier(grid, lds, (k) == lo); } while (0)
#define PH_ENV() int G = gridDim.x, bx = blockIdx.x; asm volatile("" : "+s"(G), "+s"(bx)); unsigned char* ws = (unsigned char*)karg_ptr(144); float* X = (float*)karg_ptr(136); \
                 const int tid = my_tid(); bf16_t* XN = (bf16_t*)(ws + WS_XN); (void)tid; (void)X; (void)XN; (void)G; (void)bx

template <int L> DI void run_layer(LAS unsigned char* lds, cg::grid_group& grid, int lo, int hi) {
    constexpr int P0 = 10 * L;
    if (PH_IN(P0 + 0)) for (int rep_ = 0; rep_ < (((DUP_MASK >> 0) & 1) ? 2 : 1); ++rep_) { if (rep_) grid_barrier(grid, lds, false);
        PH_ENV();
        Wts W;
        W.w_in = KIN(2) + (size_t)L * 1024 * IN_COLS; W.cmp_pe = KIN(3) + (size_t)L * 2 * 2048; W.cmp_w1 = KIN(4) + (size_t)L * 2 * 2048 * 256;
        W.cmp_w2 = KIN(5) + (size_t)L * 2 * 256 * 64; W.nsa_w_o = KIN(6) + (size_t)L * 512 * 1024; W.q_norm = KIN(7) + L * 256; W.kv_norm = KIN(8) + L * 128;
        W.w_uq = KIN(9) + (size_t)L * 256 * 768; W.w_ukv = KIN(10) + (size_t)L * 128 * 1024; W.mla_w_o = KIN(11) + (size_t)L * 512 * 1024;
        W.w_out = KIN(12) + (size_t)L * 1024 * 1024; W.w_up = KIN(14) + (size_t)L * 1024 * 4096; W.w_down = KIN(15) + (size_t)L * 4096 * 1024;
        prep_phase(W, ws, lds, L);
        unsigned* ctl = (unsigned*)(ws + WS_CTL);
        if (L == 0 && bx == 0 && tid < 2 * NL) atomicExch(ctl + tid * 64, 0u);
        norm_rows_bf16(L == 0 ? KIN(0) : X, KIN(1) + L * D, XN);
    }
    PH_SEAM(P0 + 0);
    if (PH_IN(P0 + 1)) for (int rep_ = 0; rep_ < (((DUP_MASK >> 1) & 1) ? 2 : 1); ++rep_) { if (rep_) grid_barrier(grid, lds, false);
        PH_ENV();
        pg8::Gemm g{XN, (const bf16_t*)(ws + WS_WIN), 1024, 1024}; pg8::StaticOrder So; So.init(M, NIN, G, bx);
        EpiWrap<EpiInImpl> E; E.ws = ws;
        pg8::gemm_phase(lds, g, So, E);
    }
    PH_SEAM(P0 + 1);
    if (PH_IN(P0 + 2)) for (int rep_ = 0; rep_ < (((DUP_MASK >> 2) & 1) ? 2 : 1); ++rep_) { if (rep_) grid_barrier(grid, lds, false);
        PH_ENV();
        { pg8::Gemm g{(const bf16_t*)(ws + WS_KCV), (const bf16_t*)(ws + WS_W1T), 1024, 2048}; pg8::CmpOrder So{G, bx};
          EpiWrap<EpiC1Impl> E; E.ws = ws;
          pg8::gemm_phase(lds, g, So, E); }
        const int crot = (bx + G - 32) % G;
        { pg8::Gemm g{(const bf16_t*)(ws + WS_CQ), (const bf16_t*)(ws + WS_WUQ), 256, 256}; pg8::StaticOrder So; So.init(M, 768, G, crot);
          EpiWrap<EpiUQImpl> E; E.ws = ws;
          pg8::gemm_phase(lds, g, So, E); }
        { pg8::Gemm g{(const bf16_t*)(ws + WS_T6), (const bf16_t*)(ws + WS_WUKV), 256, 256}; pg8::StaticOrder So; So.init(M, 1024, G, crot);
          EpiWrap<EpiUKVImpl> E; E.ws = ws;
          pg8::gemm_phase(lds, g, So, E); }
    }
    PH_SEAM(P0 + 2);
    if (PH_IN(P0 + 3)) for (int rep_ = 0; rep_ < (((DUP_MASK >> 3) & 1) ? 2 : 1); ++rep_) { if (rep_) grid_barrier(grid, lds, false);
        PH_ENV();
        pg8::Gemm g{(const bf16_t*)(ws + WS_HC), (const bf16_t*)(ws + WS_W2T), 256, 256}; pg8::CmpOrder So{G, bx};
        EpiWrap<EpiC2Impl> E; E.ws = ws;
        pg8::gemm_phase(lds, g, So, E);
    }
    PH_SEAM(P0 + 3);
    if (PH_IN(P0 + 4)) for (int rep_ = 0; rep_ < (((DUP_MASK >> 4) & 1) ? 2 : 1); ++rep_) { if (rep_) grid_barrier(grid, lds, false);
        PH_ENV();
        Bufs B; B.QN = (const bf16_t*)(ws + WS_QN); B.KS = (const bf16_t*)(ws + WS_KS); B.KW = (const bf16_t*)(ws + WS_KW); B.VST = (const bf16_t*)(ws + WS_VST);
        B.VWT = (const bf16_t*)(ws + WS_VWT); B.KCMP = (const bf16_t*)(ws + WS_KCMP); B.VCMPT = (const bf16_t*)(ws + WS_VCMPT); B.QM = (const bf16_t*)(ws + WS_QM);
        B.KM = (const bf16_t*)(ws + WS_KM); B.KPE = (const bf16_t*)(ws + WS_KPE); B.VMT = (const bf16_t*)(ws + WS_VMT); B.GN = (const float*)(ws + WS_GN); B.OAB = XN;
#if EXP_NOATTN
        { u32x4* o = (u32x4*)XN; for (size_t i = (size_t)bx * 512 + tid; i < (size_t)M * 1024 / 8; i += (size_t)G * 512) o[i] = (u32x4){0x3c003c00u, 0x3c003c00u, 0x3c003c00u, 0x3c003c00u}; (void)B; }
#else
        attn_phase(B, lds, (unsigned*)(ws + WS_CTL) + (L * 2 + rep_) * 64);
#endif
    }
    PH_SEAM(P0 + 4);
    if (PH_IN(P0 + 5)) for (int rep_ = 0; rep_ < (((DUP_MASK >> 5) & 1) ? 2 : 1); ++rep_) { if (rep_) grid_barrier(grid, lds, false);
        PH_ENV();
        pg8::StaticOrder So; So.init(M, 1024, G, bx);
        { pg8::Gemm g{XN, (const bf16_t*)(ws + WS_WOAB), 1024, 512}; EpiWrap<EpiD1aImpl> E; E.ws = ws; pg8::gemm_phase(lds, g, So, E); }
        { pg8::Gemm g{XN + 512, (const bf16_t*)(ws + WS_WOAB) + 1024 * 512, 1024, 512}; EpiWrap<EpiD1bImpl> E; E.ws = ws; pg8::gemm_phase(lds, g, So, E); }
    }
    PH_SEAM(P0 + 5);
    if (PH_IN(P0 + 6)) for (int rep_ = 0; rep_ < (((DUP_MASK >> 6) & 1) ? 2 : 1); ++rep_) { if (rep_) grid_barrier(grid, lds, false);
        PH_ENV();
        pg8::Gemm g{(const bf16_t*)(ws + WS_MG), (const bf16_t*)(ws + WS_WOUT), 1024, 1024}; pg8::StaticOrder So; So.init(M, 1024, G, bx);
        EpiWrap<EpiD2Impl> E; E.xin = (L == 0 ? KIN(0) : X); E.X = X;
        pg8::gemm_phase(lds, g, So, E);
    }
    PH_SEAM(P0 + 6);
    if (PH_IN(P0 + 7)) for (int rep_ = 0; rep_ < (((DUP_MASK >> 7) & 1) ? 2 : 1); ++rep_) { if (rep_) grid_barrier(grid, lds, false);
        PH_ENV();
        norm_rows_bf16(X, KIN(13) + L * D, XN);
    }
    PH_SEAM(P0 + 7);
    if (PH_IN(P0 + 8)) for (int rep_ = 0; rep_ < (((DUP_MASK >> 8) & 1) ? 2 : 1); ++rep_) { if (rep_) grid_barrier(grid, lds, false);
        PH_ENV();
        pg8::Gemm g{XN, (const bf16_t*)(ws + WS_WUP), 1024, 1024}; pg8::StaticOrder So; So.init(M, FF, G, bx);
        EpiWrap<EpiUpImpl> E; E.ws = ws;
        pg8::gemm_phase(lds, g, So, E);
    }
    PH_SEAM(P0 + 8);
    if (PH_IN(P0 + 9)) for (int rep_ = 0; rep_ < (((DUP_MASK >> 9) & 1) ? 2 : 1); ++rep_) { if (rep_) grid_barrier(grid, lds, false);
        PH_ENV();
        pg8::Gemm g{(const bf16_t*)(ws + WS_HF), (const bf16_t*)(ws + WS_WDN), 4096, 4096}; pg8::StaticOrder So; So.init(M, 1024, G, bx);
        EpiWrap<EpiD2Impl> E; E.xin = X; E.X = X;
        pg8::gemm_phase(lds, g, So, E);
    }
    PH_SEAM(P0 + 9);
}

__global__ void __launch_bounds__(512, 2) mega(Params P) {
    extern __shared__ __attribute__((aligned(16))) unsigned char lds_raw[];
    LAS unsigned char* lds = (LAS unsigned char*)lds_raw;
    cg::grid_group grid = cg::this_grid();
    const int lo = P.ph_lo, hi = P.ph_hi;
    if (threadIdx.x < 2) ((volatile LAS unsigned*)(lds + MISC_OFF + 64))[threadIdx.x] = 0u;
    if (blockIdx.x == 0 && hi - lo > 1) { unsigned* bar = (unsigned*)((unsigned char*)karg_ptr(144) + WS_BAR);
        for (int i = threadIdx.x; i < XCD_BAR_WORDS; i += 512) __hip_atomic_store(bar + i, 0u, __ATOMIC_RELAXED, __HIP_MEMORY_SCOPE_AGENT); }
    __syncthreads();
    run_layer<0>(lds, grid, lo, hi);
    run_layer<1>(lds, grid, lo, hi);
    run_layer<2>(lds, grid, lo, hi);
    run_layer<3>(lds, grid, lo, hi);
    if (PH_IN(39) && PH_IN(40)) {   }
    if (PH_IN(40)) { float* X = (float*)karg_ptr(136); norm_rows_f32_inplace(X, KIN(16)); }
}

extern "C" void kernel_launch(void* const* d_in, const int* in_sizes, int n_in, void* d_out, int out_size, void* d_ws, size_t ws_size, hipStream_t stream) {
    static int grid = 0;
    if (grid == 0) {
        if (n_in != 17 || out_size != M * D || ws_size < WS_END) { fprintf(stderr, "kernel_launch: unexpected shapes (n_in %d out %d ws %zu)\n", n_in, out_size, ws_size); grid = -1; return; }
        int dev = 0, cus = 0, per_cu = 0;
        hipGetDevice(&dev);
        hipDeviceGetAttribute(&cus, hipDeviceAttributeMultiprocessorCount, dev);
        if (hipFuncSetAttribute((const void*)mega, hipFuncAttributeMaxDynamicSharedMemorySize, LDS_BYTES) != hipSuccess) { fprintf(stderr, "kernel_launch: hipFuncSetAttribute failed\n"); grid = -1; return; }
        if (hipOccupancyMaxActiveBlocksPerMultiprocessor(&per_cu, (const void*)mega, 512, LDS_BYTES) != hipSuccess || per_cu < 1) { fprintf(stderr, "kernel_launch: occupancy query gave %d\n", per_cu); per_cu = 1; }
        (void)hipGetLastError();
        grid = cus * per_cu;
    }
    if (grid < 0) return;
    Params p{};
    for (int i = 0; i < 17; ++i) p.in[i] = (const float*)d_in[i];
    p.out = (float*)d_out; p.ws = (unsigned char*)d_ws;
#if MK_MULTI
    for (int ph = 0; ph <= 40; ++ph) {
        p.ph_lo = ph; p.ph_hi = ph + 1;
        hipLaunchKernelGGL(mega, dim3(grid), dim3(512), LDS_BYTES, stream, p);
    }
#else
    p.ph_lo = 0; p.ph_hi = 41;
    void* args[] = {&p};
    hipError_t e = hipLaunchCooperativeKernel((const void*)mega, dim3(grid), dim3(512), args, LDS_BYTES, stream);
    if (e != hipSuccess) fprintf(stderr, "kernel_launch: cooperative launch failed: %s (grid %d)\n", hipGetErrorString(e), grid);
#endif
}
```

Measured before the change: 8.194 ms.

## Deepen attention prefetch pipeline, batch LDS fragment loads, vectorize weight prep

The attention tile loop now keeps two register stages, prefetching the tile two steps ahead, and splits the K and V double buffers into separate LDS regions. K and V fragments are loaded from LDS in bulk before the MFMA chains, which run under raised wave priority. The weight-prep transposes for several matrices switch to a vectorized float4 loader, and the grid barrier takes a compile-time first-call flag. This costs more VGPRs and a reshuffled LDS map (MISC moved near the end), which could hurt occupancy. STAG_* macros are added but unused.

```diff
diff --git a/kernel.hip b/kernel.hip
--- a/kernel.hip
+++ b/kernel.hip
@@ -15,6 +15,15 @@
 #endif
 #ifndef DUP_MASK
 #define DUP_MASK 0
+#endif
+#ifndef ATT_DUP
+#define ATT_DUP 0
+#endif
+#ifndef STAG_CMP
+#define STAG_CMP false
+#define STAG_SLC false
+#define STAG_WIN true
+#define STAG_MLA true
 #endif
 #ifndef MK_MULTI
 #define MK_MULTI 0
@@ -79,8 +88,8 @@
 static_assert(WS_WUKV + 512 * 1024 <= WS_WOUT, "ws map");
 
 constexpr int LDS_BYTES = 147456;
-constexpr int MISC_OFF = 131072;
-constexpr int AT_K = 0, AT_V = 13312, AT_BUF = 22528  , AT_IMP = 45056, AT_SEL = 61440, AT_LIST = 61952, AT_CNT = 62208, AT_ACC = 65536;
+constexpr int MISC_OFF = 147200;
+constexpr int AT_K = 0, AT_KB = 13312  , AT_V = 26624, AT_VB = 9216  , AT_IMP = 54272, AT_SEL = 70656, AT_LIST = 71168, AT_CNT = 71424, AT_ACC = 71680;
 
 namespace pg8 {
 constexpr int BM = 256, BK = 64, HALF = 128, HTB = HALF * BK * 2, NXCD = 8, WGM = 8;
@@ -376,22 +385,35 @@
     constexpr int KSTR = DQK * 2 + 16;
     const int r = lane & 31, h = lane >> 5;
     const int rp = (r & 0x13) | ((r & 4) << 1) | ((r & 8) >> 1);
+    bf16x8 kf[2][DQK / 16];
+#pragma unroll
+    for (int kt = 0; kt < 2; ++kt)
+#pragma unroll
+        for (int ks = 0; ks < DQK / 16; ++ks) kf[kt][ks] = *(const LAS bf16x8*)(sK + (32 * kt + rp) * KSTR + ks * 32 + h * 16);
+    __builtin_amdgcn_sched_barrier(0);
+    __builtin_amdgcn_s_setprio(1);
 #pragma unroll
     for (int kt = 0; kt < 2; ++kt) {
         f32x16 a;
 #pragma unroll
         for (int i = 0; i < 16; ++i) a[i] = 0.f;
 #pragma unroll
-        for (int ks = 0; ks < DQK / 16; ++ks) {
-            const bf16x8 kf = *(const LAS bf16x8*)(sK + (32 * kt + rp) * KSTR + ks * 32 + h * 16);
-            a = MFMA32(kf, qf[ks], a);
-        }
+        for (int ks = 0; ks < DQK / 16; ++ks) a = MFMA32(kf[kt][ks], qf[ks], a);
         s[kt] = a;
     }
-}
-
-template <bool LANEOFF> DI void pv_step(const f32x16 (&s)[2], const LAS unsigned char* sV, unsigned keep, f32x16 (&o)[2], int lane) {
+    __builtin_amdgcn_s_setprio(0);
+}
+DI void v_load(bf16x8 (&vf)[2][2][2], const LAS unsigned char* sV, int lane) {
     const int h = lane >> 5, r = lane & 31;
+#pragma unroll
+    for (int kt = 0; kt < 2; ++kt)
+#pragma unroll
+        for (int s2 = 0; s2 < 2; ++s2)
+#pragma unroll
+            for (int dt = 0; dt < 2; ++dt) vf[kt][s2][dt] = *(const LAS bf16x8*)(sV + (32 * dt + r) * 144 + (32 * kt + 16 * s2 + 8 * h) * 2);
+}
+
+template <bool LANEOFF> DI void pack_p(const f32x16 (&s)[2], unsigned keep, u32x4 (&pp)[4]) {
 #pragma unroll
     for (int kt = 0; kt < 2; ++kt)
 #pragma unroll
@@ -399,13 +421,20 @@
             u32x4 pw = {pk2(s[kt][8 * s2 + 0], s[kt][8 * s2 + 1]), pk2(s[kt][8 * s2 + 2], s[kt][8 * s2 + 3]),
                         pk2(s[kt][8 * s2 + 4], s[kt][8 * s2 + 5]), pk2(s[kt][8 * s2 + 6], s[kt][8 * s2 + 7])};
             if constexpr (LANEOFF) { pw[0] &= keep; pw[1] &= keep; pw[2] &= keep; pw[3] &= keep; }
-            const bf16x8 pb = __builtin_bit_cast(bf16x8, pw);
-#pragma unroll
-            for (int dt = 0; dt < 2; ++dt) {
-                const bf16x8 va = *(const LAS bf16x8*)(sV + (32 * dt + r) * 144 + (32 * kt + 16 * s2 + 8 * h) * 2);
-                o[dt] = MFMA32(va, pb, o[dt]);
-            }
-        }
+            pp[kt * 2 + s2] = pw;
+        }
+}
+DI void pv_packed(const u32x4 (&pp)[4], const bf16x8 (&vf)[2][2][2], f32x16 (&o)[2]) {
+    __builtin_amdgcn_s_setprio(1);
+#pragma unroll
+    for (int kt = 0; kt < 2; ++kt)
+#pragma unroll
+        for (int s2 = 0; s2 < 2; ++s2) {
+            const bf16x8 pb = __builtin_bit_cast(bf16x8, pp[kt * 2 + s2]);
+#pragma unroll
+            for (int dt = 0; dt < 2; ++dt) o[dt] = MFMA32(vf[kt][s2][dt], pb, o[dt]);
+        }
+    __builtin_amdgcn_s_setprio(0);
 }
 template <class Mask> DI void softmax_masked(f32x16 (&s)[2], int tile, const Mask& mask, float c, float& m, float& l, f32x16 (&o)[2], int lane) {
     const int h = lane >> 5;
@@ -457,53 +486,43 @@
     l += sum;
 }
 
-template <int DQK, bool LANEOFF, class TileOf, class Mask, class Skip>
+struct TileRegs { u32x4 k, v, p; };
+template <int DQK, bool LANEOFF, bool STAG, class TileOf, class Mask, class Skip>
 DI void attn_run(LAS unsigned char* lds, const bf16_t* Kg, const bf16_t* Kpe, const bf16_t* Vg, int ldv, int ntiles,
                  const TileOf& tile_of, const Mask& mask, const Skip& skip, float c, const bf16x8 (&qf)[DQK / 16], float& m, float& l, f32x16 (&o)[2]) {
     constexpr int KSTR = DQK * 2 + 16;
     const int tid = my_tid(), lane = tid & 63;
     const int krow = tid >> 3, kch = tid & 7, prow = (tid >> 2) & 63, pch = tid & 3;
-    u32x4 kreg = {0, 0, 0, 0}, vreg = {0, 0, 0, 0}, preg = {0, 0, 0, 0};
-    __syncthreads();
-    if (ntiles > 0) {
-        const int t = tile_of(0);
-        kreg = *(const u32x4*)(Kg + ((size_t)(t * 64 + krow)) * 64 + kch * 8);
-        vreg = *(const u32x4*)(Vg + (size_t)krow * ldv + t * 64 + kch * 8);
-        if constexpr (DQK == 96) { if (tid < 256) preg = *(const u32x4*)(Kpe + ((size_t)(t * 64 + prow)) * 32 + pch * 8); }
-        *(LAS u32x4*)(lds + AT_K + krow * KSTR + kch * 16) = kreg;
-        *(LAS u32x4*)(lds + AT_V + krow * 144 + kch * 16) = vreg;
-        if constexpr (DQK == 96) { if (tid < 256) *(LAS u32x4*)(lds + AT_K + prow * KSTR + 128 + pch * 16) = preg; }
-    }
-    __syncthreads();
-    for (int i = 0; i < ntiles; ++i) {
-        const int t = tile_of(i);
-        const int cb = (i & 1) * AT_BUF, nb = AT_BUF - cb;
-        const bool more = i + 1 < ntiles;
-        if (more) {
-            const int t2 = tile_of(i + 1);
-            kreg = *(const u32x4*)(Kg + ((size_t)(t2 * 64 + krow)) * 64 + kch * 8);
-            vreg = *(const u32x4*)(Vg + (size_t)krow * ldv + t2 * 64 + kch * 8);
-            if constexpr (DQK == 96) { if (tid < 256) preg = *(const u32x4*)(Kpe + ((size_t)(t2 * 64 + prow)) * 32 + pch * 8); }
-        }
-        if (!skip(t)) {
-            f32x16 s[2];
-            qk_tile<DQK>(lds + AT_K + cb, qf, s, lane);
-            if (mask.full(t)) {
-                const bool on = mask.lane_on(t);
-                softmax_full<LANEOFF>(s, on, c, m, l, o);
-                pv_step<LANEOFF>(s, lds + AT_V + cb, on ? 0xffffffffu : 0u, o, lane);
-            } else {
-                softmax_masked(s, t, mask, c, m, l, o, lane);
-                pv_step<false>(s, lds + AT_V + cb, 0xffffffffu, o, lane);
-            }
-        }
-        if (more) {
-            *(LAS u32x4*)(lds + AT_K + nb + krow * KSTR + kch * 16) = kreg;
-            *(LAS u32x4*)(lds + AT_V + nb + krow * 144 + kch * 16) = vreg;
-            if constexpr (DQK == 96) { if (tid < 256) *(LAS u32x4*)(lds + AT_K + nb + prow * KSTR + 128 + pch * 16) = preg; }
-        }
-        __syncthreads();
-    }
+    TileRegs RA, RB;
+    asm volatile("" : "=v"(RA.k), "=v"(RA.v), "=v"(RA.p), "=v"(RB.k), "=v"(RB.v), "=v"(RB.p));
+#define ATT_LOAD(R, tt) do { const int t_ = (tt); (R).k = *(const u32x4*)(Kg + ((size_t)(t_ * 64 + krow)) * 64 + kch * 8); (R).v = *(const u32x4*)(Vg + (size_t)krow * ldv + t_ * 64 + kch * 8); \
+        if constexpr (DQK == 96) { if (tid < 256) (R).p = *(const u32x4*)(Kpe + ((size_t)(t_ * 64 + prow)) * 32 + pch * 8); } } while (0)
+#define ATT_WRITE(R, kb_, vb_) do { *(LAS u32x4*)(lds + AT_K + (kb_) + krow * KSTR + kch * 16) = (R).k; *(LAS u32x4*)(lds + AT_V + (vb_) + krow * 144 + kch * 16) = (R).v; \
+        if constexpr (DQK == 96) { if (tid < 256) *(LAS u32x4*)(lds + AT_K + (kb_) + prow * KSTR + 128 + pch * 16) = (R).p; } } while (0)
+#define ATT_ITER(i_, RL, RW) do { const int t = tile_of(i_); const int kb = ((i_) & 1) * AT_KB, vb = ((i_) & 1) * AT_VB; \
+        if ((i_) + 2 < ntiles) ATT_LOAD(RL, tile_of((i_) + 2)); \
+        if (!skip(t)) { \
+            f32x16 s[2]; \
+            qk_tile<DQK>(lds + AT_K + kb, qf, s, lane); \
+            bf16x8 vf[2][2][2]; v_load(vf, lds + AT_V + vb, lane); \
+            unsigned keep = 0xffffffffu; \
+            if (mask.full(t)) { const bool on = mask.lane_on(t); softmax_full<LANEOFF>(s, on, c, m, l, o); if constexpr (LANEOFF) keep = on ? 0xffffffffu : 0u; } \
+            else softmax_masked(s, t, mask, c, m, l, o, lane); \
+            u32x4 pp[4]; pack_p<LANEOFF>(s, keep, pp); pv_packed(pp, vf, o); \
+        } \
+        if ((i_) + 1 < ntiles) ATT_WRITE(RW, AT_KB - kb, AT_VB - vb); \
+        __syncthreads(); } while (0)
+    __syncthreads();
+    if (ntiles > 0) { ATT_LOAD(RA, tile_of(0)); ATT_WRITE(RA, 0, 0); }
+    if (ntiles > 1) ATT_LOAD(RB, tile_of(1));
+    __syncthreads();
+    for (int i = 0; i < ntiles; i += 2) {
+        ATT_ITER(i, RA, RB);
+        if (i + 1 < ntiles) ATT_ITER(i + 1, RB, RA);
+    }
+#undef ATT_LOAD
+#undef ATT_WRITE
+#undef ATT_ITER
 }
 
 struct TileId { DI int operator()(int i) const { return i; } };
@@ -547,19 +566,19 @@
     for (int ks = 0; ks < 4; ++ks) qf[ks] = *(const bf16x8*)(B.QN + row * 512 + head * 64 + ks * 16 + hh * 8);
     for (int i = tid; i < 4096; i += 512) sImp[i] = 0u;
     const float c = 0.125f * LOG2E;
-    const f32x4 gt = {B.GN[row * 24 + head], B.GN[row * 24 + 8 + head], B.GN[row * 24 + 16 + head], 0.f};
     LAS float* stash = (LAS float*)(lds + AT_ACC + w * 8192) + lane;
     float m, l; f32x16 o[2];
     const int nct = (4 * qt + 2) / 64 + 1;
     m = -1e30f; l = 0.f; zero16(o[0]); zero16(o[1]);
-    attn_run<64, false>(lds, B.KCMP + (size_t)bg * 256 * 64, nullptr, B.VCMPT + (size_t)bg * 64 * 256, 256, nct, TileId{}, MaskCmp{tq}, NoSkip{}, c, qf, m, l, o);
+    attn_run<64, false, STAG_CMP>(lds, B.KCMP + (size_t)bg * 256 * 64, nullptr, B.VCMPT + (size_t)bg * 64 * 256, 256, nct, TileId{}, MaskCmp{tq}, NoSkip{}, c, qf, m, l, o);
     const float nmc = -m * c;
     float inv;
     { const float lt = l + __shfl_xor(l, 32); inv = lt > 0.f ? 1.f / lt : 0.f; }
+    { const float ig0 = inv * B.GN[row * 24 + head];
 #pragma unroll
     for (int dt = 0; dt < 2; ++dt)
 #pragma unroll
-        for (int e = 0; e < 16; ++e) stash[(dt * 16 + e) * 64] = o[dt][e] * (inv * gt[0]);
+        for (int e = 0; e < 16; ++e) stash[(dt * 16 + e) * 64] = o[dt][e] * ig0; }
     for (int ct = 0; ct < nct; ++ct) {
         __syncthreads();
         { const int krow = tid >> 3, kch = tid & 7;
@@ -627,8 +646,8 @@
         const int nsel = *sCnt;
         const unsigned lo = sSel[qs * 2], hi = sSel[qs * 2 + 1];
         m = -1e30f; l = 0.f; zero16(o[0]); zero16(o[1]);
-        attn_run<64, true>(lds, B.KS + (size_t)bg * S * 64, nullptr, B.VST + (size_t)bg * 64 * S, S, nsel, TileList{sList}, MaskSlc{tq, lo, hi, qt}, NoSkip{}, c, qf, m, l, o);
-        const float lt = l + __shfl_xor(l, 32); const float iv = (lt > 0.f ? 1.f / lt : 0.f) * gt[1];
+        attn_run<64, true, STAG_SLC>(lds, B.KS + (size_t)bg * S * 64, nullptr, B.VST + (size_t)bg * 64 * S, S, nsel, TileList{sList}, MaskSlc{tq, lo, hi, qt}, NoSkip{}, c, qf, m, l, o);
+        const float lt = l + __shfl_xor(l, 32); const float iv = (lt > 0.f ? 1.f / lt : 0.f) * B.GN[row * 24 + 8 + head];
 #pragma unroll
         for (int dt = 0; dt < 2; ++dt)
 #pragma unroll
@@ -637,8 +656,8 @@
     {
         const int t0 = qt >= 8 ? qt - 8 : 0;
         m = -1e30f; l = 0.f; zero16(o[0]); zero16(o[1]);
-        attn_run<64, false>(lds, B.KW + (size_t)bg * S * 64, nullptr, B.VWT + (size_t)bg * 64 * S, S, qt - t0 + 1, TileOff{t0}, MaskWin{tq, qt * 64 + (w & 1) * 32}, NoSkip{}, c, qf, m, l, o);
-        const float lt = l + __shfl_xor(l, 32); const float iv = (lt > 0.f ? 1.f / lt : 0.f) * gt[2];
+        attn_run<64, false, STAG_WIN>(lds, B.KW + (size_t)bg * S * 64, nullptr, B.VWT + (size_t)bg * 64 * S, S, qt - t0 + 1, TileOff{t0}, MaskWin{tq, qt * 64 + (w & 1) * 32}, NoSkip{}, c, qf, m, l, o);
+        const float lt = l + __shfl_xor(l, 32); const float iv = (lt > 0.f ? 1.f / lt : 0.f) * B.GN[row * 24 + 16 + head];
 #pragma unroll
         for (int dt = 0; dt < 2; ++dt)
 #pragma unroll
@@ -663,7 +682,7 @@
     for (int ks = 0; ks < 6; ++ks) qf[ks] = *(const bf16x8*)(B.QM + row * 768 + h * 96 + ks * 16 + hh * 8);
     const float c = 0.10206207261596575f * LOG2E;
     float m = -1e30f, l = 0.f; f32x16 o[2]; zero16(o[0]); zero16(o[1]);
-    attn_run<96, false>(lds, B.KM + (size_t)(b * 8 + h) * S * 64, B.KPE + (size_t)b * S * 32, B.VMT + (size_t)(b * 8 + h) * 64 * S, S, 4 * (qb + 1),
+    attn_run<96, false, STAG_MLA>(lds, B.KM + (size_t)(b * 8 + h) * S * 64, B.KPE + (size_t)b * S * 32, B.VMT + (size_t)(b * 8 + h) * 64 * S, S, 4 * (qb + 1),
                  TileId{}, MaskCausal{tq, qb * 256 + w * 32}, SkipAbove{qb * 256 + w * 32 + 31}, c, qf, m, l, o);
     const float lt = l + __shfl_xor(l, 32); const float iv = lt > 0.f ? 1.f / lt : 0.f;
     bf16_t* orow = B.OAB + row * 1024 + 512 + h * 64;
@@ -697,6 +716,9 @@
               for (int e = threadIdx.x; e < 2048; e += 512) *(u32x4*)(B.OAB + ((size_t)b * S + qb * 256 + (e >> 3)) * 1024 + 512 + h * 64 + (e & 7) * 8) = (u32x4){0x3c003c00u, 0x3c003c00u, 0x3c003c00u, 0x3c003c00u}; }
 #else
             mla_unit(B, lds, (i & 63) >> 3, i & 7, 15 - (i >> 6));
+#if ATT_DUP == 1
+            __syncthreads(); mla_unit(B, lds, (i & 63) >> 3, i & 7, 15 - (i >> 6));
+#endif
 #endif
         } else {
 #if EXP_ATT == 1
@@ -704,6 +726,9 @@
               for (int e = threadIdx.x; e < 2048; e += 512) *(u32x4*)(B.OAB + ((size_t)b * S + qt * 64 + (e >> 5)) * 1024 + g * 256 + (e & 31) * 8) = (u32x4){0x3c003c00u, 0x3c003c00u, 0x3c003c00u, 0x3c003c00u}; }
 #else
             nsa_unit(B, lds, (i & 15) >> 1, i & 1, 63 - (i >> 4));
+#if ATT_DUP == 2
+            __syncthreads(); nsa_unit(B, lds, (i & 15) >> 1, i & 1, 63 - (i >> 4));
+#endif
 #endif
         }
     }
@@ -781,21 +806,37 @@
       *(u32x4*)(dst + (size_t)(n0 + n) * ldd + k0 + kc * 8) = o; }
     __syncthreads();
 }
+DI void prep_tile_vec(const float* src, int ldsrc, LAS float* scr, bf16_t* dst, int ldd, int n0, int k0) {
+    const int tid = my_tid();
+#pragma unroll
+    for (int it = 0; it < 2; ++it) { const int kk = it * 32 + (tid >> 4), n4 = (tid & 15) * 4;
+        const f32x4 v = *(const f32x4*)(src + (size_t)(k0 + kk) * ldsrc + n4);
+        LAS float* d = scr + kk * 65 + n4; d[0] = v[0]; d[1] = v[1]; d[2] = v[2]; d[3] = v[3]; }
+    __syncthreads();
+    { const int n = tid >> 3, kc = tid & 7; const LAS float* s = scr + (kc * 8) * 65 + n;
+      u32x4 o = {pk2(s[0], s[65]), pk2(s[130], s[195]), pk2(s[260], s[325]), pk2(s[390], s[455])};
+      *(u32x4*)(dst + (size_t)(n0 + n) * ldd + k0 + kc * 8) = o; }
+    __syncthreads();
+}
 DI void prep_phase(const Wts& W, unsigned char* ws, LAS unsigned char* lds, int layer) {
     LAS float* scr = (LAS float*)lds;
     const int tid = my_tid();
     constexpr int T0 = 960, T1 = T0 + 256, T2 = T1 + 32, T3 = T2 + 256, T4 = T3 + 48, T5 = T4 + 64, T6_ = T5 + 256, T7 = T6_ + 1024, T8 = T7 + 1024, TB = T8 + 8;
     for (int job = blockIdx.x; job < TB; job += gridDim.x) {
         int r = job;
-        if (r < T0) { prep_tile<0>(W, scr, (bf16_t*)(ws + WS_WIN), 1024, (r >> 4) * 64, (r & 15) * 64); continue; }
+        if (r < T0) { const int n0 = (r >> 4) * 64, k0 = (r & 15) * 64;
+            if ((n0 >= 1280 && n0 < 1536) || n0 >= 1792) prep_tile_vec(W.w_in + map_in(n0), IN_COLS, scr, (bf16_t*)(ws + WS_WIN), 1024, n0, k0);
+            else prep_tile<0>(W, scr, (bf16_t*)(ws + WS_WIN), 1024, n0, k0);
+            continue; }
         if (r < T1) { r -= T0; prep_tile<1>(W, scr, (bf16_t*)(ws + WS_W1T), 2048, (r >> 5) * 64, (r & 31) * 64); continue; }
         if (r < T2) { r -= T1; prep_tile<2>(W, scr, (bf16_t*)(ws + WS_W2T), 256, (r >> 2) * 64, (r & 3) * 64); continue; }
-        if (r < T3) { r -= T2; prep_tile<3>(W, scr, (bf16_t*)(ws + WS_WOAB), 512, (r >> 3) * 64, (r & 7) * 64); continue; }
+        if (r < T3) { r -= T2; const int n0 = (r >> 3) * 64, k0 = (r & 7) * 64;
+            prep_tile_vec(n0 < 1024 ? W.nsa_w_o + n0 : W.mla_w_o + (n0 - 1024), 1024, scr, (bf16_t*)(ws + WS_WOAB), 512, n0, k0); continue; }
         if (r < T4) { r -= T3; prep_tile<4>(W, scr, (bf16_t*)(ws + WS_WUQ), 256, (r >> 2) * 64, (r & 3) * 64); continue; }
         if (r < T5) { r -= T4; prep_tile<5>(W, scr, (bf16_t*)(ws + WS_WUKV), 256, (r >> 2) * 64, (r & 3) * 64); continue; }
-        if (r < T6_) { r -= T5; prep_tile<6>(W, scr, (bf16_t*)(ws + WS_WOUT), 1024, (r >> 4) * 64, (r & 15) * 64); continue; }
-        if (r < T7) { r -= T6_; prep_tile<7>(W, scr, (bf16_t*)(ws + WS_WUP), 1024, (r >> 4) * 64, (r & 15) * 64); continue; }
-        if (r < T8) { r -= T7; prep_tile<8>(W, scr, (bf16_t*)(ws + WS_WDN), 4096, (r >> 6) * 64, (r & 63) * 64); continue; }
+        if (r < T6_) { r -= T5; const int n0 = (r >> 4) * 64; prep_tile_vec(W.w_out + n0, 1024, scr, (bf16_t*)(ws + WS_WOUT), 1024, n0, (r & 15) * 64); continue; }
+        if (r < T7) { r -= T6_; const int n0 = (r >> 4) * 64; prep_tile_vec(W.w_up + n0, 4096, scr, (bf16_t*)(ws + WS_WUP), 1024, n0, (r & 15) * 64); continue; }
+        if (r < T8) { r -= T7; const int n0 = (r >> 6) * 64; prep_tile_vec(W.w_down + n0, 1024, scr, (bf16_t*)(ws + WS_WDN), 4096, n0, (r & 63) * 64); continue; }
         {
             r -= T8; const int j = r >> 2, hc = r & 3, kk = tid >> 6, hx = tid & 63, h = hc * 64 + hx;
             float a = 0.f;
@@ -888,9 +929,9 @@
     }
     __syncthreads();
 }
-DI void grid_barrier(cg::grid_group& grid, LAS unsigned char* lds, bool first) {
+template <bool FIRST> DI void grid_barrier(cg::grid_group& grid, LAS unsigned char* lds) {
     unsigned* bar = (unsigned*)((unsigned char*)karg_ptr(144) + WS_BAR);
-    if (first) {
+    if constexpr (FIRST) {
         grid_barrier_cg(grid);
         if (threadIdx.x == 0) (void)xb_add(&bar[XB_XCNT(xb_xcc_id())], 1u);
     } else {
@@ -899,13 +940,13 @@
 }
 
 #define PH_IN(k) (lo <= (k) && (k) < hi)
-#define PH_SEAM(k) do { if (PH_IN(k) && PH_IN((k) + 1)) grid_barrier(grid, lds, (k) == lo); } while (0)
+#define PH_SEAM(k) do { if (PH_IN(k) && PH_IN((k) + 1)) grid_barrier<(k) == 0>(grid, lds); } while (0)
 #define PH_ENV() int G = gridDim.x, bx = blockIdx.x; asm volatile("" : "+s"(G), "+s"(bx)); unsigned char* ws = (unsigned char*)karg_ptr(144); float* X = (float*)karg_ptr(136); \
                  const int tid = my_tid(); bf16_t* XN = (bf16_t*)(ws + WS_XN); (void)tid; (void)X; (void)XN; (void)G; (void)bx
 
 template <int L> DI void run_layer(LAS unsigned char* lds, cg::grid_group& grid, int lo, int hi) {
     constexpr int P0 = 10 * L;
-    if (PH_IN(P0 + 0)) for (int rep_ = 0; rep_ < (((DUP_MASK >> 0) & 1) ? 2 : 1); ++rep_) { if (rep_) grid_barrier(grid, lds, false);
+    if (PH_IN(P0 + 0)) for (int rep_ = 0; rep_ < ((((DUP_MASK >> 0) & 1) && L > 0) ? 2 : 1); ++rep_) { if (rep_) grid_barrier<false>(grid, lds);
         PH_ENV();
         Wts W;
         W.w_in = KIN(2) + (size_t)L * 1024 * IN_COLS; W.cmp_pe = KIN(3) + (size_t)L * 2 * 2048; W.cmp_w1 = KIN(4) + (size_t)L * 2 * 2048 * 256;
@@ -918,14 +959,14 @@
         norm_rows_bf16(L == 0 ? KIN(0) : X, KIN(1) + L * D, XN);
     }
     PH_SEAM(P0 + 0);
-    if (PH_IN(P0 + 1)) for (int rep_ = 0; rep_ < (((DUP_MASK >> 1) & 1) ? 2 : 1); ++rep_) { if (rep_) grid_barrier(grid, lds, false);
+    if (PH_IN(P0 + 1)) for (int rep_ = 0; rep_ < (((DUP_MASK >> 1) & 1) ? 2 : 1); ++rep_) { if (rep_) grid_barrier<false>(grid, lds);
         PH_ENV();
         pg8::Gemm g{XN, (const bf16_t*)(ws + WS_WIN), 1024, 1024}; pg8::StaticOrder So; So.init(M, NIN, G, bx);
         EpiWrap<EpiInImpl> E; E.ws = ws;
         pg8::gemm_phase(lds, g, So, E);
     }
     PH_SEAM(P0 + 1);
-    if (PH_IN(P0 + 2)) for (int rep_ = 0; rep_ < (((DUP_MASK >> 2) & 1) ? 2 : 1); ++rep_) { if (rep_) grid_barrier(grid, lds, false);
+    if (PH_IN(P0 + 2)) for (int rep_ = 0; rep_ < (((DUP_MASK >> 2) & 1) ? 2 : 1); ++rep_) { if (rep_) grid_barrier<false>(grid, lds);
         PH_ENV();
         { pg8::Gemm g{(const bf16_t*)(ws + WS_KCV), (const bf16_t*)(ws + WS_W1T), 1024, 2048}; pg8::CmpOrder So{G, bx};
           EpiWrap<EpiC1Impl> E; E.ws = ws;
@@ -939,14 +980,14 @@
           pg8::gemm_phase(lds, g, So, E); }
     }
     PH_SEAM(P0 + 2);
-    if (PH_IN(P0 + 3)) for (int rep_ = 0; rep_ < (((DUP_MASK >> 3) & 1) ? 2 : 1); ++rep_) { if (rep_) grid_barrier(grid, lds, false);
+    if (PH_IN(P0 + 3)) for (int rep_ = 0; rep_ < (((DUP_MASK >> 3) & 1) ? 2 : 1); ++rep_) { if (rep_) grid_barrier<false>(grid, lds);
         PH_ENV();
         pg8::Gemm g{(const bf16_t*)(ws + WS_HC), (const bf16_t*)(ws + WS_W2T), 256, 256}; pg8::CmpOrder So{G, bx};
         EpiWrap<EpiC2Impl> E; E.ws = ws;
         pg8::gemm_phase(lds, g, So, E);
     }
     PH_SEAM(P0 + 3);
-    if (PH_IN(P0 + 4)) for (int rep_ = 0; rep_ < (((DUP_MASK >> 4) & 1) ? 2 : 1); ++rep_) { if (rep_) grid_barrier(grid, lds, false);
+    if (PH_IN(P0 + 4)) for (int rep_ = 0; rep_ < (((DUP_MASK >> 4) & 1) ? 2 : 1); ++rep_) { if (rep_) grid_barrier<false>(grid, lds);
         PH_ENV();
         Bufs B; B.QN = (const bf16_t*)(ws + WS_QN); B.KS = (const bf16_t*)(ws + WS_KS); B.KW = (const bf16_t*)(ws + WS_KW); B.VST = (const bf16_t*)(ws + WS_VST);
         B.VWT = (const bf16_t*)(ws + WS_VWT); B.KCMP = (const bf16_t*)(ws + WS_KCMP); B.VCMPT = (const bf16_t*)(ws + WS_VCMPT); B.QM = (const bf16_t*)(ws + WS_QM);
@@ -958,33 +999,33 @@
 #endif
     }
     PH_SEAM(P0 + 4);
-    if (PH_IN(P0 + 5)) for (int rep_ = 0; rep_ < (((DUP_MASK >> 5) & 1) ? 2 : 1); ++rep_) { if (rep_) grid_barrier(grid, lds, false);
+    if (PH_IN(P0 + 5)) for (int rep_ = 0; rep_ < (((DUP_MASK >> 5) & 1) ? 2 : 1); ++rep_) { if (rep_) grid_barrier<false>(grid, lds);
         PH_ENV();
         pg8::StaticOrder So; So.init(M, 1024, G, bx);
         { pg8::Gemm g{XN, (const bf16_t*)(ws + WS_WOAB), 1024, 512}; EpiWrap<EpiD1aImpl> E; E.ws = ws; pg8::gemm_phase(lds, g, So, E); }
         { pg8::Gemm g{XN + 512, (const bf16_t*)(ws + WS_WOAB) + 1024 * 512, 1024, 512}; EpiWrap<EpiD1bImpl> E; E.ws = ws; pg8::gemm_phase(lds, g, So, E); }
     }
     PH_SEAM(P0 + 5);
-    if (PH_IN(P0 + 6)) for (int rep_ = 0; rep_ < (((DUP_MASK >> 6) & 1) ? 2 : 1); ++rep_) { if (rep_) grid_barrier(grid, lds, false);
+    if (PH_IN(P0 + 6)) for (int rep_ = 0; rep_ < (((DUP_MASK >> 6) & 1) ? 2 : 1); ++rep_) { if (rep_) grid_barrier<false>(grid, lds);
         PH_ENV();
         pg8::Gemm g{(const bf16_t*)(ws + WS_MG), (const bf16_t*)(ws + WS_WOUT), 1024, 1024}; pg8::StaticOrder So; So.init(M, 1024, G, bx);
         EpiWrap<EpiD2Impl> E; E.xin = (L == 0 ? KIN(0) : X); E.X = X;
         pg8::gemm_phase(lds, g, So, E);
     }
     PH_SEAM(P0 + 6);
-    if (PH_IN(P0 + 7)) for (int rep_ = 0; rep_ < (((DUP_MASK >> 7) & 1) ? 2 : 1); ++rep_) { if (rep_) grid_barrier(grid, lds, false);
+    if (PH_IN(P0 + 7)) for (int rep_ = 0; rep_ < (((DUP_MASK >> 7) & 1) ? 2 : 1); ++rep_) { if (rep_) grid_barrier<false>(grid, lds);
         PH_ENV();
         norm_rows_bf16(X, KIN(13) + L * D, XN);
     }
     PH_SEAM(P0 + 7);
-    if (PH_IN(P0 + 8)) for (int rep_ = 0; rep_ < (((DUP_MASK >> 8) & 1) ? 2 : 1); ++rep_) { if (rep_) grid_barrier(grid, lds, false);
+    if (PH_IN(P0 + 8)) for (int rep_ = 0; rep_ < (((DUP_MASK >> 8) & 1) ? 2 : 1); ++rep_) { if (rep_) grid_barrier<false>(grid, lds);
         PH_ENV();
         pg8::Gemm g{XN, (const bf16_t*)(ws + WS_WUP), 1024, 1024}; pg8::StaticOrder So; So.init(M, FF, G, bx);
         EpiWrap<EpiUpImpl> E; E.ws = ws;
         pg8::gemm_phase(lds, g, So, E);
     }
     PH_SEAM(P0 + 8);
-    if (PH_IN(P0 + 9)) for (int rep_ = 0; rep_ < (((DUP_MASK >> 9) & 1) ? 2 : 1); ++rep_) { if (rep_) grid_barrier(grid, lds, false);
+    if (PH_IN(P0 + 9)) for (int rep_ = 0; rep_ < (((DUP_MASK >> 9) & 1) ? 2 : 1); ++rep_) { if (rep_) grid_barrier<false>(grid, lds);
         PH_ENV();
         pg8::Gemm g{(const bf16_t*)(ws + WS_HF), (const bf16_t*)(ws + WS_WDN), 4096, 4096}; pg8::StaticOrder So; So.init(M, 1024, G, bx);
         EpiWrap<EpiD2Impl> E; E.xin = X; E.X = X;
```

After: 8.192 ms. About the same (-0.0%).
